# Kernel optimization log

Measured on AMD Instinct MI355X. Metric: run time of the kernel, lower is better.

## Reference

```python
"""Hybrid autoregressive decoder trunk: one layer, one inference step for a prompt group and a sample group sharing the same weights.

Layer (pre-norm, adaLN-modulated by a per-sequence vector c):
  h  = RMSNorm(x) * (1 + scale1) + shift1
  z  = h @ W_in, with columns partitioned into an NSA head group (8 heads) and a retention head group (8 heads)
  x  = x + gate1 * (concat(NSA(z_nsa), Retention(z_ret)) @ W_out)
  h2 = RMSNorm(x) * (1 + scale2) + shift2
  x  = x + gate2 * ConvFFN(h2)      (up-proj -> causal depthwise conv width 3 on the gate branch -> SiLU gate -> down-proj)
  y  = RMSNorm_final(x)
NSA = compressed-block branch + gathered top-k selected-block branch + sliding-window branch, each with its own K/V,
combined by sigmoid gates; a T5 relative-position bias table (32 buckets x 8 heads, shared by all layers) is added to
all NSA logits. Retention = RetNet multi-scale decay, chunkwise recurrent form, rotary q/k, per-head group norm, swish gate.

Inputs:
  x_prompt (BATCH, SEQ, D_MODEL), x_sample (DEC_BATCH, DEC_SEQ, D_MODEL)
  cache_cmp_kv (DEPTH, N_POOL, PAGE_SIZE, 2, N_KV, HEAD_DIM)   paged K/V rows of the compressed branch
  cache_slc_kv (DEPTH, N_POOL, PAGE_SIZE, 2, N_KV, HEAD_DIM)   paged K/V rows of the selected branch
  state_win_kv (DEPTH, DEC_BATCH, min(WINDOW, PAST_LEN), 2, N_KV, HEAD_DIM)  sliding-window K/V buffer
  state_ret (DEPTH, DEC_BATCH, N_RET_HEADS, RET_DK, RET_DV)    retention state
  state_conv (DEPTH, DEC_BATCH, CONV_W - 1, D_FF)              last up-projected gate rows of the ConvFFN
  page_table (DEC_BATCH, N_PAGES) int32, N_PAGES = PAST_LEN // PAGE_SIZE
  c_prompt (BATCH, D_MODEL), c_sample (DEC_BATCH, D_MODEL), then the weights.
Output tuple:
  y_prompt (BATCH, SEQ, D_MODEL), y_sample (DEC_BATCH, DEC_SEQ, D_MODEL),
  new_cmp_kv_prompt (DEPTH, BATCH, SEQ, 2, N_KV, HEAD_DIM), new_cmp_kv_sample (DEPTH, DEC_BATCH, DEC_SEQ, 2, N_KV, HEAD_DIM),
  new_slc_kv_prompt (DEPTH, BATCH, SEQ, 2, N_KV, HEAD_DIM), new_slc_kv_sample (DEPTH, DEC_BATCH, DEC_SEQ, 2, N_KV, HEAD_DIM),
  new_win_kv_prompt (DEPTH, BATCH, min(WINDOW, SEQ), 2, N_KV, HEAD_DIM),
  new_win_kv_sample (DEPTH, DEC_BATCH, min(WINDOW, PAST_LEN + DEC_SEQ), 2, N_KV, HEAD_DIM),
  new_ret_prompt (DEPTH, BATCH, N_RET_HEADS, RET_DK, RET_DV), new_ret_sample (DEPTH, DEC_BATCH, N_RET_HEADS, RET_DK, RET_DV),
  new_conv_prompt (DEPTH, BATCH, CONV_W - 1, D_FF), new_conv_sample (DEPTH, DEC_BATCH, CONV_W - 1, D_FF)
"""
import math, functools
import jax, jax.numpy as jnp
from jax import lax
import numpy as np

D_MODEL = 1024
BATCH = 1
SEQ = 16384
DEPTH = 1
DEC_BATCH = 32
DEC_SEQ = 1
PAST_LEN = 16384
PAGE_SIZE = 128

HEAD_DIM = 64
N_NSA_HEADS = 8
N_KV = 2
N_RET_HEADS = 8
RET_DK = 64
RET_DV = 64
D_NSA = N_NSA_HEADS * HEAD_DIM
D_RET = N_RET_HEADS * RET_DV
D_MIX = D_NSA + D_RET
CMP_BLOCK = 32
CMP_STRIDE = 16
CMP_HID = 128
SLC_BLOCK = 64
N_SEL = 16
WINDOW = 512
Q_BLOCK = 128
RET_CHUNK = 128
N_BUCKETS = 32
REL_MAX_DIST = 1024
D_FF = 2816
CONV_W = 3
RMS_EPS = 1e-6
GN_EPS = 1e-5
ROPE_BASE = 10000.0
NEG_INF = -1e30
FORCE_SCORE = 1e4
SPLITS = (D_NSA, 2 * N_KV * HEAD_DIM, 2 * N_KV * HEAD_DIM, 2 * N_KV * HEAD_DIM, 3 * N_NSA_HEADS, N_RET_HEADS * RET_DK, N_RET_HEADS * RET_DK, D_RET, D_RET)
D_IN = D_NSA + 6 * N_KV * HEAD_DIM + 3 * N_NSA_HEADS + 2 * N_RET_HEADS * RET_DK + 2 * D_RET


def rmsnorm(x, g):
    xf = x.astype(jnp.float32)
    y = xf * lax.rsqrt(jnp.mean(xf * xf, axis=-1, keepdims=True) + RMS_EPS)
    return (y * g).astype(x.dtype)


def adaln(c, w, b):
    mod = jax.nn.silu(c) @ w + b
    return [m[:, None, :] for m in jnp.split(mod, 6, axis=-1)]


def rel_bucket(dist):
    n = jnp.maximum(dist, 0)
    max_exact = N_BUCKETS // 2
    nf = jnp.maximum(n, 1).astype(jnp.float32)
    large = max_exact + (jnp.log(nf / max_exact) / math.log(REL_MAX_DIST / max_exact) * (N_BUCKETS - max_exact)).astype(jnp.int32)
    return jnp.where(n < max_exact, n, jnp.minimum(large, N_BUCKETS - 1))


def head_bias(dist, table):
    tq, n = dist.shape
    b = jnp.take(table, rel_bucket(dist), axis=0)
    return b.reshape(tq, n, N_KV, N_NSA_HEADS // N_KV).transpose(2, 3, 0, 1)


def masked_softmax(s, mask):
    s = jnp.where(mask, s.astype(jnp.float32), NEG_INF)
    return jax.nn.softmax(s, axis=-1) * mask


def rope(x, pos):
    half = x.shape[-1] // 2
    inv = ROPE_BASE ** (-jnp.arange(half, dtype=jnp.float32) / half)
    ang = pos.astype(jnp.float32)[:, None] * inv[None, :]
    cos, sin = jnp.cos(ang)[None, :, None, :], jnp.sin(ang)[None, :, None, :]
    x1, x2 = x[..., :half].astype(jnp.float32), x[..., half:].astype(jnp.float32)
    return jnp.concatenate([x1 * cos - x2 * sin, x1 * sin + x2 * cos], axis=-1).astype(x.dtype)


def split_projection(hn, w_in):
    B, T = hn.shape[:2]
    cuts = [int(v) for v in np.cumsum(SPLITS)[:-1]]
    q_a, kv_c, kv_s, kv_w, gt, q_r, k_r, v_r, g_r = jnp.split(hn @ w_in, cuts, axis=-1)
    kvs = lambda a: a.reshape(B, T, 2, N_KV, HEAD_DIM)
    gates = jax.nn.sigmoid(gt.astype(jnp.float32)).reshape(B, T, 3, N_NSA_HEADS).astype(hn.dtype)
    return (q_a.reshape(B, T, N_NSA_HEADS, HEAD_DIM), kvs(kv_c), kvs(kv_s), kvs(kv_w), gates,
            q_r.reshape(B, T, N_RET_HEADS, RET_DK), k_r.reshape(B, T, N_RET_HEADS, RET_DK),
            v_r.reshape(B, T, N_RET_HEADS, RET_DV), g_r)


def compress(k, pe, w1, w2):
    B, L, G, dh = k.shape
    kc = k.reshape(B, L // CMP_STRIDE, CMP_STRIDE, G, dh)
    lo = jnp.einsum('bnlgd,ldh->bngh', kc, w1[:CMP_STRIDE])
    hi = jnp.einsum('bnlgd,ldh->bngh', kc, w1[CMP_STRIDE:])
    pe_term = jnp.einsum('ld,ldh->h', pe, w1)
    hid = jax.nn.gelu(lo[:, :-1] + hi[:, 1:] + pe_term)
    return jnp.einsum('bngh,he->bnge', hid, w2)


def cmp_to_slc(imp, ns):
    nc = imp.shape[-1]
    r = SLC_BLOCK // CMP_STRIDE
    pad = [(0, 0)] * (imp.ndim - 1) + [(1, r * ns - nc)]
    pp = jnp.pad(imp, pad)
    return pp[..., :r * ns].reshape(*imp.shape[:-1], ns, r).sum(-1) + pp[..., r::r]


def nsa_attend(q, t_pos, kcmp, vcmp, ks_blk, vs_blk, kw, vw, w_pos, gates, table):
    B, Tq = q.shape[:2]
    G, R = N_KV, N_NSA_HEADS // N_KV
    qg = q.reshape(B, Tq, G, R, HEAD_DIM) * (HEAD_DIM ** -0.5)
    nc = kcmp.shape[1]
    c_end = CMP_STRIDE * jnp.arange(nc) + (CMP_BLOCK - 1)
    d_c = t_pos[:, None] - c_end[None, :]
    s_c = jnp.einsum('btgrd,bngd->bgrtn', qg, kcmp) + head_bias(d_c, table)
    p_c = masked_softmax(s_c, d_c >= 0)
    o_c = jnp.einsum('bgrtn,bngd->btgrd', p_c.astype(vcmp.dtype), vcmp)
    ns = ks_blk.shape[1]
    n_sel = min(N_SEL, ns)
    imp = cmp_to_slc(p_c.sum(axis=2), ns)
    blk = jnp.arange(ns)
    cur = t_pos // SLC_BLOCK
    valid = blk[None, :] * SLC_BLOCK <= t_pos[:, None]
    forced = (blk[None, :] == 0) | (blk[None, :] == cur[:, None]) | (blk[None, :] == cur[:, None] - 1)
    score = jnp.where(valid, jnp.where(forced, FORCE_SCORE, imp), NEG_INF)
    _, idx = lax.top_k(score, n_sel)
    b_i = jnp.arange(B)[:, None, None, None]
    g_i = jnp.arange(G)[None, :, None, None]
    k_sel = ks_blk[b_i, idx, :, g_i]
    v_sel = vs_blk[b_i, idx, :, g_i]
    s_pos = idx[..., None] * SLC_BLOCK + jnp.arange(SLC_BLOCK)
    d_s = t_pos[None, None, :, None, None] - s_pos
    bias_s = jnp.moveaxis(table.reshape(N_BUCKETS, G, R)[rel_bucket(d_s), g_i[..., None]], -1, 2)
    s_s = jnp.einsum('btgrd,bgtkld->bgrtkl', qg, k_sel) + bias_s
    p_s = masked_softmax(s_s.reshape(B, G, R, Tq, -1), (d_s >= 0).reshape(B, G, 1, Tq, -1)).reshape(s_s.shape)
    o_s = jnp.einsum('bgrtkl,bgtkld->btgrd', p_s.astype(v_sel.dtype), v_sel)
    d_w = t_pos[:, None] - w_pos[None, :]
    s_w = jnp.einsum('btgrd,bsgd->bgrts', qg, kw) + head_bias(d_w, table)
    p_w = masked_softmax(s_w, (d_w >= 0) & (d_w <= WINDOW) & (w_pos >= 0)[None, :])
    o_w = jnp.einsum('bgrts,bsgd->btgrd', p_w.astype(vw.dtype), vw)
    g = gates.reshape(B, Tq, 3, G, R, 1)
    o = g[:, :, 0] * o_c + g[:, :, 1] * o_s + g[:, :, 2] * o_w
    return o.reshape(B, Tq, D_NSA)


def nsa_prompt(q_a, kv_c, kv_s, kv_w, gates, lp, table):
    B, S = q_a.shape[:2]
    kcmp = compress(kv_c[:, :, 0], lp['cmp_pe_k'], lp['w_cmp1_k'], lp['w_cmp2_k'])
    vcmp = compress(kv_c[:, :, 1], lp['cmp_pe_v'], lp['w_cmp1_v'], lp['w_cmp2_v'])
    ks_blk = kv_s[:, :, 0].reshape(B, S // SLC_BLOCK, SLC_BLOCK, N_KV, HEAD_DIM)
    vs_blk = kv_s[:, :, 1].reshape(B, S // SLC_BLOCK, SLC_BLOCK, N_KV, HEAD_DIM)
    kw_pad = jnp.pad(kv_w, ((0, 0), (WINDOW, 0), (0, 0), (0, 0), (0, 0)))

    def one_block(i):
        start = i * Q_BLOCK
        qb = lax.dynamic_slice_in_dim(q_a, start, Q_BLOCK, axis=1)
        gb = lax.dynamic_slice_in_dim(gates, start, Q_BLOCK, axis=1)
        kwb = lax.dynamic_slice_in_dim(kw_pad, start, Q_BLOCK + WINDOW, axis=1)
        t_pos = start + jnp.arange(Q_BLOCK)
        w_pos = start - WINDOW + jnp.arange(Q_BLOCK + WINDOW)
        return nsa_attend(qb, t_pos, kcmp, vcmp, ks_blk, vs_blk, kwb[:, :, 0], kwb[:, :, 1], w_pos, gb, table)

    o = lax.map(one_block, jnp.arange(S // Q_BLOCK))
    return jnp.moveaxis(o, 0, 1).reshape(B, S, D_NSA), kv_w[:, -WINDOW:]


def nsa_sample(q_a, kv_c, kv_s, kv_w, gates, lp, table, cache_c, cache_s, win_buf, page_table):
    B, T = q_a.shape[:2]
    P = page_table.shape[1] * PAGE_SIZE
    L = P + T
    Lp = -(-L // SLC_BLOCK) * SLC_BLOCK
    t_pos = P + jnp.arange(T)

    def full_rows(cache, new):
        past = cache[page_table].reshape(B, P, 2, N_KV, HEAD_DIM)
        rows = jnp.concatenate([past, new.astype(past.dtype)], axis=1)
        return jnp.pad(rows, ((0, 0), (0, Lp - L), (0, 0), (0, 0), (0, 0)))

    c_rows = full_rows(cache_c, kv_c)
    s_rows = full_rows(cache_s, kv_s)
    kcmp = compress(c_rows[:, :, 0], lp['cmp_pe_k'], lp['w_cmp1_k'], lp['w_cmp2_k'])
    vcmp = compress(c_rows[:, :, 1], lp['cmp_pe_v'], lp['w_cmp1_v'], lp['w_cmp2_v'])
    ks_blk = s_rows[:, :, 0].reshape(B, Lp // SLC_BLOCK, SLC_BLOCK, N_KV, HEAD_DIM)
    vs_blk = s_rows[:, :, 1].reshape(B, Lp // SLC_BLOCK, SLC_BLOCK, N_KV, HEAD_DIM)
    win = jnp.concatenate([win_buf.astype(kv_w.dtype), kv_w], axis=1)
    w_pos = P - win_buf.shape[1] + jnp.arange(win.shape[1])
    o = nsa_attend(q_a, t_pos, kcmp, vcmp, ks_blk, vs_blk, win[:, :, 0], win[:, :, 1], w_pos, gates, table)
    return o, win[:, -WINDOW:]


def retention_scan(q, k, v, s0, chunk):
    B, T, H, dk = q.shape
    dv = v.shape[-1]
    n_ch = T // chunk
    log_g = jnp.log1p(-jnp.exp2(-5.0 - jnp.arange(H, dtype=jnp.float32)))
    n = jnp.arange(chunk, dtype=jnp.float32)
    diff = n[:, None] - n[None, :]
    decay_in = jnp.where(diff >= 0, jnp.exp(jnp.maximum(diff, 0.0)[None] * log_g[:, None, None]), 0.0)
    decay_q = jnp.exp((n[None, :] + 1.0) * log_g[:, None]).T[None, :, :, None]
    decay_k = jnp.exp((chunk - 1.0 - n)[None, :] * log_g[:, None]).T[None, :, :, None]
    decay_c = jnp.exp(chunk * log_g)[None, :, None, None]

    def to_chunks(a):
        return jnp.moveaxis(a.astype(jnp.float32).reshape(B, n_ch, chunk, H, a.shape[-1]), 1, 0)

    def step(s, inp):
        qc, kc, vc = inp
        att = jnp.einsum('bnhd,bmhd->bhnm', qc, kc) * decay_in
        o = jnp.einsum('bhnm,bmhe->bnhe', att, vc) + jnp.einsum('bnhd,bhde->bnhe', qc, s) * decay_q
        s = s * decay_c + jnp.einsum('bmhd,bmhe->bhde', kc * decay_k, vc)
        return s, o

    s, o = lax.scan(step, s0.astype(jnp.float32), (to_chunks(q), to_chunks(k), to_chunks(v)))
    return jnp.moveaxis(o, 0, 1).reshape(B, T, H, dv), s


def retention_group(q, k, v, g, pos, s0, chunk, gn_g):
    B, T = q.shape[:2]
    q = rope(q, pos)
    k = rope(k, pos) * (RET_DK ** -0.5)
    o, s = retention_scan(q, k, v, s0, chunk)
    mu = jnp.mean(o, axis=-1, keepdims=True)
    var = jnp.mean(jnp.square(o - mu), axis=-1, keepdims=True)
    o = ((o - mu) * lax.rsqrt(var + GN_EPS)).reshape(B, T, D_RET) * gn_g
    return (jax.nn.silu(g.astype(jnp.float32)) * o).astype(g.dtype), s


def conv_ffn(hn, buf, w_up, conv_w, conv_b, w_down):
    T = hn.shape[1]
    a_g, a_v = jnp.split(hn @ w_up, 2, axis=-1)
    ext = jnp.concatenate([buf.astype(a_g.dtype), a_g], axis=1)
    conv = conv_b
    for j in range(CONV_W):
        conv = conv + conv_w[j] * ext[:, j:j + T]
    h = jax.nn.silu(conv) * a_v
    return h @ w_down, ext[:, T:]


def decoder_layer(x, c, lp, table, pos, nsa_mixer, ret_state, ret_chunk, conv_buf):
    sh1, sc1, gt1, sh2, sc2, gt2 = adaln(c, lp['w_ada'], lp['b_ada'])
    hn = rmsnorm(x, lp['norm_mix_g']) * (1 + sc1) + sh1
    q_a, kv_c, kv_s, kv_w, gates, q_r, k_r, v_r, g_r = split_projection(hn, lp['w_in'])
    o_a, win_new = nsa_mixer(q_a, kv_c, kv_s, kv_w, gates)
    o_r, ret_new = retention_group(q_r, k_r, v_r, g_r, pos, ret_state, ret_chunk, lp['ret_gn_g'])
    x = x + gt1 * (jnp.concatenate([o_a, o_r.astype(o_a.dtype)], axis=-1) @ lp['w_out'])
    hn2 = rmsnorm(x, lp['norm_ffn_g']) * (1 + sc2) + sh2
    f, conv_new = conv_ffn(hn2, conv_buf, lp['w_up'], lp['conv_w'], lp['conv_b'], lp['w_down'])
    x = x + gt2 * f
    return x, kv_c, kv_s, win_new, ret_new, conv_new


def setup_inputs(seed: int = 0) -> dict:
    key = jax.random.key(seed)
    ks = jax.random.split(key, 32)
    n_pages = PAST_LEN // PAGE_SIZE
    n_pool = (5 * DEC_BATCH * n_pages + 3) // 4
    win_buf = min(WINDOW, PAST_LEN)
    nrm = lambda k, shape, s: jax.random.normal(k, shape, jnp.float32) * s
    page_table = jax.random.permutation(ks[7], n_pool)[:DEC_BATCH * n_pages].reshape(DEC_BATCH, n_pages).astype(jnp.int32)
    return {
        'x_prompt': nrm(ks[0], (BATCH, SEQ, D_MODEL), 1.0),
        'x_sample': nrm(ks[1], (DEC_BATCH, DEC_SEQ, D_MODEL), 1.0),
        'cache_cmp_kv': nrm(ks[2], (DEPTH, n_pool, PAGE_SIZE, 2, N_KV, HEAD_DIM), 1.0),
        'cache_slc_kv': nrm(ks[3], (DEPTH, n_pool, PAGE_SIZE, 2, N_KV, HEAD_DIM), 1.0),
        'state_win_kv': nrm(ks[4], (DEPTH, DEC_BATCH, win_buf, 2, N_KV, HEAD_DIM), 1.0),
        'state_ret': nrm(ks[5], (DEPTH, DEC_BATCH, N_RET_HEADS, RET_DK, RET_DV), 0.5),
        'state_conv': nrm(ks[6], (DEPTH, DEC_BATCH, CONV_W - 1, D_FF), 1.0),
        'page_table': page_table,
        'c_prompt': nrm(ks[8], (BATCH, D_MODEL), 1.0),
        'c_sample': nrm(ks[9], (DEC_BATCH, D_MODEL), 1.0),
        'w_ada': nrm(ks[10], (DEPTH, D_MODEL, 6 * D_MODEL), 0.5 * D_MODEL ** -0.5),
        'b_ada': nrm(ks[11], (DEPTH, 6 * D_MODEL), 0.02),
        'norm_mix_g': 1.0 + nrm(ks[12], (DEPTH, D_MODEL), 0.05),
        'w_in': nrm(ks[13], (DEPTH, D_MODEL, D_IN), D_MODEL ** -0.5),
        'cmp_pe_k': nrm(ks[14], (DEPTH, CMP_BLOCK, HEAD_DIM), 0.5),
        'cmp_pe_v': nrm(ks[15], (DEPTH, CMP_BLOCK, HEAD_DIM), 0.5),
        'w_cmp1_k': nrm(ks[16], (DEPTH, CMP_BLOCK, HEAD_DIM, CMP_HID), (CMP_BLOCK * HEAD_DIM) ** -0.5),
        'w_cmp1_v': nrm(ks[17], (DEPTH, CMP_BLOCK, HEAD_DIM, CMP_HID), (CMP_BLOCK * HEAD_DIM) ** -0.5),
        'w_cmp2_k': nrm(ks[18], (DEPTH, CMP_HID, HEAD_DIM), CMP_HID ** -0.5),
        'w_cmp2_v': nrm(ks[19], (DEPTH, CMP_HID, HEAD_DIM), CMP_HID ** -0.5),
        'rel_bias_table': nrm(ks[20], (N_BUCKETS, N_NSA_HEADS), 0.5),
        'ret_gn_g': 1.0 + nrm(ks[21], (DEPTH, D_RET), 0.05),
        'w_out': nrm(ks[22], (DEPTH, D_MIX, D_MODEL), D_MIX ** -0.5),
        'norm_ffn_g': 1.0 + nrm(ks[23], (DEPTH, D_MODEL), 0.05),
        'w_up': nrm(ks[24], (DEPTH, D_MODEL, 2 * D_FF), D_MODEL ** -0.5),
        'conv_w': nrm(ks[25], (DEPTH, CONV_W, D_FF), CONV_W ** -0.5),
        'conv_b': nrm(ks[26], (DEPTH, D_FF), 0.02),
        'w_down': nrm(ks[27], (DEPTH, D_FF, D_MODEL), D_FF ** -0.5),
        'final_g': 1.0 + nrm(ks[28], (D_MODEL,), 0.05),
    }


def reference(x_prompt, x_sample, cache_cmp_kv, cache_slc_kv, state_win_kv, state_ret, state_conv, page_table,
              c_prompt, c_sample, w_ada, b_ada, norm_mix_g, w_in, cmp_pe_k, cmp_pe_v, w_cmp1_k, w_cmp1_v,
              w_cmp2_k, w_cmp2_v, rel_bias_table, ret_gn_g, w_out, norm_ffn_g, w_up, conv_w, conv_b, w_down, final_g):
    B, S = x_prompt.shape[:2]
    T = x_sample.shape[1]
    P = page_table.shape[1] * PAGE_SIZE
    xp, xs = x_prompt, x_sample
    cmp_p, cmp_s, slc_p, slc_s, win_p, win_s, ret_p, ret_s, conv_p, conv_s = [], [], [], [], [], [], [], [], [], []
    for l in range(DEPTH):
        lp = {'w_ada': w_ada[l], 'b_ada': b_ada[l], 'norm_mix_g': norm_mix_g[l], 'w_in': w_in[l],
              'cmp_pe_k': cmp_pe_k[l], 'cmp_pe_v': cmp_pe_v[l], 'w_cmp1_k': w_cmp1_k[l], 'w_cmp1_v': w_cmp1_v[l],
              'w_cmp2_k': w_cmp2_k[l], 'w_cmp2_v': w_cmp2_v[l], 'ret_gn_g': ret_gn_g[l], 'w_out': w_out[l],
              'norm_ffn_g': norm_ffn_g[l], 'w_up': w_up[l], 'conv_w': conv_w[l], 'conv_b': conv_b[l], 'w_down': w_down[l]}
        xp, a0, a1, a2, a3, a4 = decoder_layer(
            xp, c_prompt, lp, rel_bias_table, jnp.arange(S),
            functools.partial(nsa_prompt, lp=lp, table=rel_bias_table),
            jnp.zeros((B, N_RET_HEADS, RET_DK, RET_DV), jnp.float32), min(RET_CHUNK, S),
            jnp.zeros((B, CONV_W - 1, D_FF), xp.dtype))
        xs, b0, b1, b2, b3, b4 = decoder_layer(
            xs, c_sample, lp, rel_bias_table, P + jnp.arange(T),
            functools.partial(nsa_sample, lp=lp, table=rel_bias_table, cache_c=cache_cmp_kv[l],
                              cache_s=cache_slc_kv[l], win_buf=state_win_kv[l], page_table=page_table),
            state_ret[l], T, state_conv[l])
        cmp_p.append(a0); slc_p.append(a1); win_p.append(a2); ret_p.append(a3); conv_p.append(a4)
        cmp_s.append(b0); slc_s.append(b1); win_s.append(b2); ret_s.append(b3); conv_s.append(b4)
    y_prompt = rmsnorm(xp, final_g)
    y_sample = rmsnorm(xs, final_g)
    return (y_prompt, y_sample, jnp.stack(cmp_p), jnp.stack(cmp_s), jnp.stack(slc_p), jnp.stack(slc_s),
            jnp.stack(win_p), jnp.stack(win_s), jnp.stack(ret_p), jnp.stack(ret_s), jnp.stack(conv_p), jnp.stack(conv_s))
```

## Files before the change

### kernel.hip

```cpp
#include <hip/hip_runtime.h>
#include <cstdio>
#include <cstdint>

#ifndef DBG_SKIP_MIX
#define DBG_SKIP_MIX 0
#endif
#ifndef DBG_NO_NSA
#define DBG_NO_NSA 0
#endif
#ifndef PROBE_DUP
#define PROBE_DUP -1
#endif
#ifndef MK_ONE_LAUNCH
#define MK_ONE_LAUNCH 1
#endif

#define LAS __attribute__((address_space(3)))
typedef unsigned short bf16_t;
typedef short bf16x8 __attribute__((ext_vector_type(8)));
typedef float f32x4 __attribute__((ext_vector_type(4)));
typedef float f32x2 __attribute__((ext_vector_type(2)));
typedef float f32x16 __attribute__((ext_vector_type(16)));
typedef unsigned u32x4 __attribute__((ext_vector_type(4)));
typedef unsigned u32x2 __attribute__((ext_vector_type(2)));

constexpr int SEQ = 16384, DM = 1024, NB = 32, DFF = 2816, NZ = 3584  , PAST = 16384;
constexpr int MROWS = SEQ + NB;
constexpr size_t O_YP = 0, O_YS = 16777216, O_CMP_P = 16809984, O_CMP_S = 21004288, O_SLC_P = 21012480, O_SLC_S = 25206784,
                 O_WIN_P = 25214976, O_WIN_S = 25346048, O_RET_P = 29540352, O_RET_S = 29573120, O_CONV_P = 30621696, O_CONV_S = 30627328, O_END = 30807552;
constexpr int ZC_QA = 0, ZC_KVC = 512, ZC_KVS = 768, ZC_KVW = 1024, ZC_QR = 1280, ZC_KR = 1792, ZC_VR = 2304, ZC_GR = 2816, ZC_GT = 3328;

constexpr size_t al256(size_t x) { return (x + 255) & ~(size_t)255; }
constexpr size_t WS_BAR = 0;
constexpr size_t WS_MODP = 16384;
constexpr size_t WS_MOD = WS_MODP + al256((size_t)8 * 33 * 6144 * 4);
constexpr size_t WS_ROPE = WS_MOD + al256((size_t)33 * 6144 * 4);
constexpr size_t WS_BIAS = WS_ROPE + al256((size_t)2 * 16385 * 32 * 4);
constexpr size_t WS_WIN_T = WS_BIAS + al256((size_t)8 * 1032 * 4);
constexpr size_t WS_WOUT_T = WS_WIN_T + (size_t)NZ * 1024 * 2;
constexpr size_t WS_WUP_T = WS_WOUT_T + (size_t)1024 * 1024 * 2;
constexpr size_t WS_WDN_T = WS_WUP_T + (size_t)5632 * 1024 * 2;
constexpr size_t WS_W1T = WS_WDN_T + (size_t)1024 * 2816 * 2;
constexpr size_t WS_W2T = WS_W1T + (size_t)2 * 128 * 2048 * 2;
constexpr size_t WS_PET = WS_W2T + (size_t)2 * 64 * 128 * 2;
constexpr size_t WS_HN = WS_PET + 8192;
constexpr size_t WS_QA = WS_HN + (size_t)(SEQ + 256) * 1024 * 2;
constexpr size_t WS_KVC = WS_QA + (size_t)SEQ * 512 * 2;
constexpr size_t WS_KVS = WS_KVC + (size_t)SEQ * 256 * 2;
constexpr size_t WS_KVW = WS_KVS + (size_t)SEQ * 256 * 2;
constexpr size_t WS_QR = WS_KVW + (size_t)SEQ * 256 * 2;
constexpr size_t WS_KR = WS_QR + (size_t)SEQ * 512 * 2;
constexpr size_t WS_VR = WS_KR + (size_t)SEQ * 512 * 2;
constexpr size_t WS_GR = WS_VR + (size_t)SEQ * 512 * 2;
constexpr size_t WS_GATES = WS_GR + (size_t)SEQ * 512 * 2;
constexpr size_t WS_ZS = WS_GATES + (size_t)SEQ * 24 * 4;
constexpr size_t WS_UC = WS_ZS + (size_t)NB * NZ * 4;
constexpr size_t WS_SC = WS_UC + (size_t)128 * 8 * 4096 * 4;
constexpr size_t WS_MIX = WS_SC + (size_t)128 * 8 * 4096 * 4;
constexpr size_t WS_X1 = WS_MIX + (size_t)(SEQ + 256) * 1024 * 2;
constexpr size_t WS_HN2 = WS_X1 + (size_t)(SEQ + 32) * 1024 * 4;
constexpr size_t WS_AG = WS_HN2 + (size_t)(SEQ + 256) * 1024 * 2;
constexpr size_t WS_AV = WS_AG + (size_t)SEQ * DFF * 2;
constexpr size_t WS_H = WS_AV + (size_t)SEQ * DFF * 2;
constexpr size_t WS_AGS = WS_H + (size_t)SEQ * DFF * 2;
constexpr size_t WS_AVS = WS_AGS + (size_t)NB * DFF * 4;
constexpr size_t WS_HS = WS_AVS + (size_t)NB * DFF * 4;
constexpr size_t WS_KCMP = WS_HS + (size_t)NB * DFF * 2;
constexpr size_t WS_VST = WS_KCMP + (size_t)2 * 1024 * 128 * 2;
constexpr size_t WS_OW = WS_VST + (size_t)2 * 64 * SEQ * 2;
constexpr size_t WS_KCMPS = WS_OW + (size_t)SEQ * 512 * 4;
constexpr size_t WS_KBM = WS_KCMPS + (size_t)NB * 2 * 1024 * 128 * 2;
constexpr size_t WS_KCM = WS_KBM + 2048;
constexpr size_t WS_OC = WS_KBM + 4096;
constexpr size_t WS_END = WS_OC + (size_t)SEQ * 512 * 4;

struct Params {
    const float *x_p, *x_s, *cache_c, *cache_s, *st_win, *st_ret, *st_conv; const int* page_tab;
    const float *c_p, *c_s, *w_ada, *b_ada, *g_mix, *w_in, *pe_k, *pe_v, *w1_k, *w1_v, *w2_k, *w2_v, *table, *gn_g, *w_out, *g_ffn, *w_up, *conv_w, *conv_b, *w_down, *g_fin;
    float* out; unsigned char* ws; long long ph_lo, ph_hi;
};

typedef __bf16 bf16v2_t __attribute__((ext_vector_type(2)));
__device__ __forceinline__ unsigned cvt_pk_bf16(float lo, float hi) { const f32x2 v = {lo, hi}; const bf16v2_t b = __builtin_convertvector(v, bf16v2_t); return __builtin_bit_cast(unsigned, b); }
__device__ __forceinline__ bf16_t f2bf(float f) { unsigned u = __float_as_uint(f); u += 0x7FFFu + ((u >> 16) & 1u); return (bf16_t)(u >> 16); }
__device__ __forceinline__ float bf2f(bf16_t b) { return __uint_as_float(((unsigned)b) << 16); }
__device__ __forceinline__ float wave_sum(float v) {
#pragma unroll
    for (int o = 32; o >= 1; o >>= 1) v += __shfl_xor(v, o);
    return v;
}
__device__ __forceinline__ float sigmoidf_(float x) { return 1.0f / (1.0f + __expf(-x)); }

#define XB_TMO      128
#define XB_XCNT(j)  (256  + 64 * (j))
#define XB_XSUB(j)  (1280 + 64 * (j))
#define XB_XGEN(j)  (2304 + 64 * (j))
#define XB_TOP      3328
#define XB_TOPGEN   3392
#define XCD_BAR_WORDS 3456
#define XB_SPIN_CAP (1u << 18)
__device__ __forceinline__ unsigned xb_ld(unsigned* p)              { return __hip_atomic_load(p, __ATOMIC_RELAXED, __HIP_MEMORY_SCOPE_AGENT); }
__device__ __forceinline__ unsigned xb_add(unsigned* p, unsigned v) { return __hip_atomic_fetch_add(p, v, __ATOMIC_RELAXED, __HIP_MEMORY_SCOPE_AGENT); }
__device__ __forceinline__ unsigned xb_xcc_id() { return (unsigned)__builtin_amdgcn_s_getreg((3 << 11) | 20) & 0xFu; }
#define XB_SPIN(cond, bar) do { unsigned _sp = 0; while (cond) { __builtin_amdgcn_s_sleep(1); \
    if ((++_sp & 255u) == 0u) { if (xb_ld(&(bar)[XB_TMO])) break; if (_sp > XB_SPIN_CAP) { atomicAdd(&(bar)[XB_TMO], 1u); break; } } } } while (0)
struct XcdBarrier { unsigned* bar; unsigned x; volatile LAS unsigned* st; };
__device__ __forceinline__ XcdBarrier xcd_barrier_post(unsigned* bar, volatile LAS unsigned* st) {
    XcdBarrier b; b.bar = bar; b.x = xb_xcc_id(); b.st = st;
    if (threadIdx.x == 0) (void)xb_add(&bar[XB_XCNT(b.x)], 1u);
    return b;
}
__device__ __forceinline__ void xcd_barrier_complete(unsigned* bar, unsigned x, unsigned& nloc, unsigned& nx) {
    const unsigned G = gridDim.x * gridDim.y * gridDim.z;
    unsigned sum, cnt, mine, sp = 0u;
    for (;;) {
        sum = 0u; cnt = 0u; mine = 0u;
#pragma unroll
        for (unsigned j = 0; j < 16; ++j) { const unsigned c = xb_ld(&bar[XB_XCNT(j)]); sum += c; cnt += (c > 0u) ? 1u : 0u; mine = (j == x) ? c : mine; }
        if (sum == G) break;
        __builtin_amdgcn_s_sleep(1);
        if ((++sp & 255u) == 0u) { if (xb_ld(&bar[XB_TMO])) break; if (sp > XB_SPIN_CAP) { atomicAdd(&bar[XB_TMO], 1u); break; } }
    }
    nloc = mine > 0u ? mine : 1u; nx = cnt > 0u ? cnt : 1u;
}
__device__ __forceinline__ void xcd_barrier(const XcdBarrier& b) {
    asm volatile("s_waitcnt vmcnt(0)" ::: "memory");
    __syncthreads();
    if (threadIdx.x == 0) {
        unsigned* bar = b.bar;
        __builtin_amdgcn_s_waitcnt(0);
        unsigned nloc = b.st[0], nx = b.st[1];
        if (nloc == 0u) { xcd_barrier_complete(bar, b.x, nloc, nx); b.st[0] = nloc; b.st[1] = nx; }
        const unsigned old = xb_add(&bar[XB_XSUB(b.x)], 1u);
        const unsigned gen = old / nloc;
        if (old + 1u == (gen + 1u) * nloc) {
            __builtin_amdgcn_fence(__ATOMIC_RELEASE, "agent");
            asm volatile("s_waitcnt vmcnt(0)" ::: "memory");
            const unsigned og = xb_add(&bar[XB_TOP], 1u);
            const unsigned tg = og / nx;
            if (og + 1u == (tg + 1u) * nx) xb_add(&bar[XB_TOPGEN], 1u);
            else XB_SPIN(xb_ld(&bar[XB_TOPGEN]) == tg, bar);
            __builtin_amdgcn_fence(__ATOMIC_ACQUIRE, "agent");
            xb_add(&bar[XB_XGEN(b.x)], 1u);
            asm volatile("s_waitcnt vmcnt(0)" ::: "memory");
        } else {
            XB_SPIN(xb_ld(&bar[XB_XGEN(b.x)]) == gen, bar);
            __builtin_amdgcn_fence(__ATOMIC_ACQUIRE, "agent");
            asm volatile("s_waitcnt vmcnt(0)" ::: "memory");
        }
    }
    __syncthreads();
}

namespace pg8 {
constexpr int BM = 256, BK = 64, HALF = 128, HTB = HALF * BK * 2, STAGE_BYTES = 8 * HTB, NXCD = 8, WGM = 8;
__host__ __device__ __forceinline__ int lds_byte(int r, int c) { const int st = (r >> 4) * 2 + (c >> 5), rr = r & 15, cc = c & 31, ob = rr * 64 + cc * 2; return st * 1024 + (ob ^ (((ob >> 9) & 1) << 5)); }
__host__ __device__ __forceinline__ void stage_rc(int b, int& R, int& C) { const int st = b / 1024, sb = b % 1024, swz = sb ^ (((sb >> 9) & 1) << 5); R = (st >> 1) * 16 + swz / 64; C = (st & 1) * 32 + (swz % 64) / 2; }
__host__ __device__ __forceinline__ int perm32(int rho) { const int n = rho >> 4, i = rho & 15; return 8 * (i >> 2) + 4 * n + (i & 3); }
struct Unit { int pm, pn; };
struct Gemm { const bf16_t* A; const bf16_t* Bt; int M, N, K; };
struct StaticOrder {
    int nM, nN, nwg, G, c;
    __host__ __device__ void init(int M, int N, int G_, int c_) { nM = M / BM; nN = N / BM; nwg = nM * nN; G = G_; c = c_; }
    __host__ __device__ bool next(int i, Unit& u) const {
        const long L = (long)i * G + c; if (L >= nwg) return false;
        int wgid = (int)L; { const int q = nwg / NXCD, r = nwg % NXCD, xcd = wgid % NXCD, off = wgid / NXCD; wgid = (xcd < r ? xcd * (q + 1) : r * (q + 1) + (xcd - r) * q) + off; }
        const int nig = WGM * nN, gid = wgid / nig, fm = gid * WGM, gsz = (nM - fm) < WGM ? (nM - fm) : WGM;
        u.pm = fm + ((wgid % nig) % gsz); u.pn = (wgid % nig) / gsz; return true;
    }
    __device__ __forceinline__ void a_ready(const Unit&) const {}
    __device__ __forceinline__ void done(const Unit&) const {}
};
template <class Epi, class Sched, bool ALIGN_EPI = false, bool SP2 = false>
__device__ __forceinline__ void gemm_phase(LAS unsigned char* lds, const Gemm g, const Sched& S, const Epi& E) {
    const int tid = threadIdx.x, wid = __builtin_amdgcn_readfirstlane(tid >> 6), lane = tid & 63, wr = wid >> 2, wc = wid & 3, fr = lane & 15, fq = lane >> 4;
    const int K = g.K, nt = K / BK;
    unsigned voffA[2], voffB[2];
#pragma unroll
    for (int i = 0; i < 2; ++i) { int R, C; stage_rc(tid * 16 + i * 8192, R, C); const int Rb = Epi::PERM ? ((R & ~31) + perm32(R & 31)) : R;
        voffA[i] = (unsigned)(R * K + C) * 2u; voffB[i] = (unsigned)(Rb * K + C) * 2u; }
    const size_t kstep = (size_t)(BK * 2);
    const size_t hstep = (size_t)HALF * K * 2;
    const size_t tstep = 2 * hstep;
    const unsigned ldsw = (unsigned)wid * 1024u;
    const int aoff = lds_byte(wr * 64 + fr, fq * 8), boff = lds_byte(wc * 32 + fr, fq * 8);
#define PG8_SA(b, h) (((b) * 2 + (h)) * HTB)
#define PG8_SB(b, h) ((4 + (b) * 2 + (h)) * HTB)
#define PG8_STAGE(bufoff, gbase, voff) do { _Pragma("unroll") for (int _i = 0; _i < 2; ++_i) \
        __builtin_amdgcn_global_load_lds((const unsigned*)((const char*)(gbase) + (voff)[_i]), (LAS unsigned*)(lds + (bufoff) + ldsw + _i * 8192), 16, 0, 0); } while (0)
#define PG8_LDA(dst, b, h) do { _Pragma("unroll") for (int m = 0; m < 4; ++m) _Pragma("unroll") for (int k = 0; k < 2; ++k) dst[m][k] = *(const LAS bf16x8*)(lds + PG8_SA(b, h) + aoff + m * 2048 + k * 1024); } while (0)
#define PG8_LDB(dst, b, h) do { _Pragma("unroll") for (int n = 0; n < 2; ++n) _Pragma("unroll") for (int k = 0; k < 2; ++k) dst[n][k] = *(const LAS bf16x8*)(lds + PG8_SB(b, h) + boff + n * 2048 + k * 1024); } while (0)
#define PG8_MMA(ai, bj, At, Bt) do { __builtin_amdgcn_s_setprio(1); _Pragma("unroll") for (int m = 0; m < 4; ++m) _Pragma("unroll") for (int n = 0; n < 2; ++n) _Pragma("unroll") for (int k = 0; k < 2; ++k) \
        acc[ai][bj][m][n] = __builtin_amdgcn_mfma_f32_16x16x32_bf16(Bt[n][k], At[m][k], acc[ai][bj][m][n], 0, 0, 0); __builtin_amdgcn_s_setprio(0); } while (0)
#define PG8_WAIT_V(n) asm volatile("s_waitcnt vmcnt(" #n ")" ::: "memory")
#define PG8_WAIT_L(n) asm volatile("s_waitcnt lgkmcnt(" #n ")" ::: "memory")
#define PG8_BAR __builtin_amdgcn_s_barrier()
#define PG8_SCHED __builtin_amdgcn_sched_barrier(0)
    Unit cur, nxt; int ui = 0;
    if (!S.next(0, cur)) return;
    f32x4 acc[2][2][4][2];
#pragma unroll
    for (int a = 0; a < 2; ++a)
#pragma unroll
        for (int b = 0; b < 2; ++b)
#pragma unroll
            for (int m = 0; m < 4; ++m)
#pragma unroll
                for (int n = 0; n < 2; ++n) acc[a][b][m][n] = (f32x4){0.f, 0.f, 0.f, 0.f};
    bf16x8 At[4][2], B0[2][2], B1[2][2];
    const char* cA = (const char*)g.A + (size_t)cur.pm * tstep; const char* cB = (const char*)g.Bt + (size_t)cur.pn * tstep;
    S.a_ready(cur);
    if constexpr (SP2) {
        PG8_STAGE(PG8_SB(0, 0), cB, voffB); PG8_STAGE(PG8_SB(0, 1), cB + hstep, voffB); PG8_STAGE(PG8_SA(0, 0), cA, voffA); PG8_STAGE(PG8_SA(0, 1), cA + hstep, voffA);
        if (wr == 1) PG8_BAR;
        PG8_WAIT_V(2); PG8_BAR;
        PG8_STAGE(PG8_SB(1, 0), cB + kstep, voffB); PG8_STAGE(PG8_SA(1, 0), cA + kstep, voffA); PG8_STAGE(PG8_SB(1, 1), cB + hstep + kstep, voffB);
        PG8_WAIT_V(6); PG8_BAR;
    } else {
        PG8_STAGE(PG8_SB(0, 0), cB, voffB); PG8_STAGE(PG8_SA(0, 0), cA, voffA); PG8_STAGE(PG8_SB(0, 1), cB + hstep, voffB); PG8_STAGE(PG8_SA(0, 1), cA + hstep, voffA);
        if (wr == 1) PG8_BAR;
        PG8_WAIT_V(4); PG8_BAR;
        PG8_STAGE(PG8_SB(1, 0), cB + kstep, voffB); PG8_STAGE(PG8_SA(1, 0), cA + kstep, voffA); PG8_STAGE(PG8_SB(1, 1), cB + hstep + kstep, voffB);
        PG8_WAIT_V(6); PG8_BAR;
    }
    for (;;) {
        const bool has_next = S.next(ui + 1, nxt);
        const char* nA = has_next ? (const char*)g.A + (size_t)nxt.pm * tstep : cA; const char* nB = has_next ? (const char*)g.Bt + (size_t)nxt.pn * tstep : cB;
        for (int t = 0; t < nt; t += 2) {
            const bool last = (t == nt - 2);
            const char* a1 = cA + (size_t)(t + 1) * kstep;
            const char* a2 = last ? nA : cA + (size_t)(t + 2) * kstep; const char* b2 = last ? nB : cB + (size_t)(t + 2) * kstep;
            const char* a3 = a2 + kstep; const char* b3 = b2 + kstep;
            if (last && has_next) S.a_ready(nxt);
            if constexpr (SP2) {
            PG8_LDB(B0, 0, 0); PG8_LDB(B1, 0, 1); PG8_SCHED; PG8_LDA(At, 0, 0); PG8_STAGE(PG8_SA(1, 1), a1 + hstep, voffA);
            PG8_WAIT_V(8); PG8_WAIT_L(0); PG8_BAR; PG8_MMA(0, 0, At, B0); PG8_MMA(0, 1, At, B1); PG8_BAR; PG8_SCHED;
            PG8_LDA(At, 0, 1); PG8_STAGE(PG8_SB(0, 0), b2, voffB); PG8_STAGE(PG8_SB(0, 1), b2 + hstep, voffB); PG8_STAGE(PG8_SA(0, 0), a2, voffA);
            PG8_WAIT_V(8); PG8_WAIT_L(0); PG8_BAR; PG8_MMA(1, 0, At, B0); PG8_MMA(1, 1, At, B1); PG8_BAR; PG8_SCHED;
            PG8_LDB(B0, 1, 0); PG8_LDB(B1, 1, 1); PG8_SCHED; PG8_LDA(At, 1, 0); PG8_STAGE(PG8_SA(0, 1), a2 + hstep, voffA);
            PG8_WAIT_V(8); PG8_WAIT_L(0); PG8_BAR; PG8_MMA(0, 0, At, B0); PG8_MMA(0, 1, At, B1); PG8_BAR; PG8_SCHED;
            PG8_LDA(At, 1, 1); PG8_STAGE(PG8_SB(1, 0), b3, voffB); PG8_STAGE(PG8_SB(1, 1), b3 + hstep, voffB); PG8_STAGE(PG8_SA(1, 0), a3, voffA);
            PG8_WAIT_V(8); PG8_WAIT_L(0); PG8_BAR; PG8_MMA(1, 0, At, B0); PG8_MMA(1, 1, At, B1); PG8_BAR; PG8_SCHED;
            } else {
            PG8_LDB(B0, 0, 0); PG8_SCHED; PG8_LDA(At, 0, 0); PG8_STAGE(PG8_SA(1, 1), a1 + hstep, voffA);
            PG8_WAIT_L(8); PG8_BAR; PG8_WAIT_L(0); PG8_MMA(0, 0, At, B0); PG8_BAR; PG8_SCHED;
            PG8_LDB(B1, 0, 1); PG8_STAGE(PG8_SB(0, 0), b2, voffB);
            PG8_BAR; PG8_WAIT_L(0); PG8_MMA(0, 1, At, B1); PG8_BAR;
            PG8_LDA(At, 0, 1); PG8_STAGE(PG8_SA(0, 0), a2, voffA);
            PG8_BAR; PG8_WAIT_L(0); PG8_MMA(1, 0, At, B0); PG8_BAR; PG8_SCHED;
            PG8_STAGE(PG8_SB(0, 1), b2 + hstep, voffB);
            PG8_WAIT_V(6); PG8_BAR; PG8_MMA(1, 1, At, B1); PG8_BAR;
            PG8_LDB(B0, 1, 0); PG8_SCHED; PG8_LDA(At, 1, 0); PG8_STAGE(PG8_SA(0, 1), a2 + hstep, voffA);
            PG8_WAIT_L(8); PG8_BAR; PG8_WAIT_L(0); PG8_MMA(0, 0, At, B0); PG8_BAR; PG8_SCHED;
            PG8_LDB(B1, 1, 1); PG8_STAGE(PG8_SB(1, 0), b3, voffB);
            PG8_BAR; PG8_WAIT_L(0); PG8_MMA(0, 1, At, B1); PG8_BAR;
            PG8_LDA(At, 1, 1); PG8_STAGE(PG8_SA(1, 0), a3, voffA);
            PG8_BAR; PG8_WAIT_L(0); PG8_MMA(1, 0, At, B0); PG8_BAR; PG8_SCHED;
            PG8_STAGE(PG8_SB(1, 1), b3 + hstep, voffB);
            PG8_WAIT_V(6); PG8_BAR; PG8_MMA(1, 1, At, B1); PG8_BAR;
            }
        }
        if constexpr (ALIGN_EPI) { if (wr == 0) PG8_BAR; }
        if constexpr (!Epi::AFTER_DRAIN) { E(acc, cur, wr, wc, fr, fq); S.done(cur); }
        if (!has_next) break;
#pragma unroll
        for (int a = 0; a < 2; ++a)
#pragma unroll
            for (int b = 0; b < 2; ++b)
#pragma unroll
                for (int m = 0; m < 4; ++m)
#pragma unroll
                    for (int n = 0; n < 2; ++n) acc[a][b][m][n] = (f32x4){0.f, 0.f, 0.f, 0.f};
        cur = nxt; cA = nA; cB = nB; ++ui;
        if constexpr (ALIGN_EPI) { if (wr == 1) PG8_BAR; }
    }
    PG8_WAIT_V(0);
    if constexpr (!ALIGN_EPI) { if (wr == 0) PG8_BAR; }
    PG8_BAR;
    if constexpr (Epi::AFTER_DRAIN) { E.fused(acc, cur, wr, wc, fr, fq, lds, wid, lane); S.done(cur); }
#undef PG8_SA
#undef PG8_SB
#undef PG8_STAGE
#undef PG8_LDA
#undef PG8_LDB
#undef PG8_MMA
#undef PG8_WAIT_V
#undef PG8_WAIT_L
#undef PG8_BAR
#undef PG8_SCHED
}
}

template <class F>
__device__ __forceinline__ void skinny32_unit(unsigned char* lds, const bf16_t* A, const bf16_t* Bt, int K, int n0, F&& f) {
    const int tid = threadIdx.x, wid = tid >> 6, lane = tid & 63, r = lane & 31, h = lane >> 5;
    const int kw = K >> 3, k0 = wid * kw;
    f32x16 acc;
#pragma unroll
    for (int i = 0; i < 16; ++i) acc[i] = 0.f;
    const bf16_t* ap = A + (size_t)r * K + k0 + 8 * h; const bf16_t* bp = Bt + (size_t)(n0 + r) * K + k0 + 8 * h;
    int ks = 0;
    for (; ks + 128 <= kw; ks += 128) {
        bf16x8 af[8], bf[8];
#pragma unroll
        for (int i = 0; i < 8; ++i) { af[i] = *(const bf16x8*)(ap + ks + 16 * i); bf[i] = *(const bf16x8*)(bp + ks + 16 * i); }
        __builtin_amdgcn_sched_barrier(0);
#pragma unroll
        for (int i = 0; i < 8; ++i) acc = __builtin_amdgcn_mfma_f32_32x32x16_bf16(af[i], bf[i], acc, 0, 0, 0);
    }
    if (ks < kw) {
        bf16x8 af[6], bf[6];
#pragma unroll
        for (int i = 0; i < 6; ++i) { const int kk = (ks + 16 * i < kw) ? ks + 16 * i : ks; af[i] = *(const bf16x8*)(ap + kk); bf[i] = *(const bf16x8*)(bp + kk); }
        __builtin_amdgcn_sched_barrier(0);
#pragma unroll
        for (int i = 0; i < 6; ++i) if (ks + 16 * i < kw) acc = __builtin_amdgcn_mfma_f32_32x32x16_bf16(af[i], bf[i], acc, 0, 0, 0);
    }
    float* red = (float*)lds;
#pragma unroll
    for (int i = 0; i < 16; ++i) { const int m = (i & 3) + 8 * (i >> 2) + 4 * h; red[wid * 1024 + m * 32 + r] = acc[i]; }
    __syncthreads();
    for (int e = tid; e < 1024; e += 512) { float s = 0.f;
#pragma unroll
        for (int w = 0; w < 8; ++w) s += red[w * 1024 + e];
        f(e >> 5, n0 + (e & 31), s); }
    __syncthreads();
}

__device__ __forceinline__ int map_win(int n) { return n < 1280 ? n : (n < 3328 ? n + 24 : (n < 3352 ? n - 2048 : -1)); }
struct TrDesc { const float* src; bf16_t* dst; int ldsrc, K, n0, k0, mode; };
__device__ __forceinline__ void tr_load(const TrDesc& d, float (&v)[8]) {
    const int tid = threadIdx.x, nn = tid & 63, kk0 = tid >> 6; const int n = d.n0 + nn; const int sc = (d.mode == 1) ? map_win(n) : n;
#pragma unroll
    for (int i = 0; i < 8; ++i) { const int kk = kk0 + 8 * i; v[i] = (sc >= 0) ? d.src[(size_t)(d.k0 + kk) * d.ldsrc + sc] : 0.f; }
}
__device__ __forceinline__ void tr_store(float* t, const TrDesc& d, const float (&v)[8]) {
    const int tid = threadIdx.x, nn = tid & 63, kk0 = tid >> 6;
#pragma unroll
    for (int i = 0; i < 8; ++i) t[nn * 65 + kk0 + 8 * i] = v[i];
    __syncthreads();
    const int r = tid >> 3, ks = (tid & 7) * 8; const float* row = t + r * 65 + ks;
    u32x4 w; w.x = cvt_pk_bf16(row[0], row[1]); w.y = cvt_pk_bf16(row[2], row[3]); w.z = cvt_pk_bf16(row[4], row[5]); w.w = cvt_pk_bf16(row[6], row[7]);
    *(u32x4*)(d.dst + (size_t)(d.n0 + r) * d.K + d.k0 + ks) = w;
    __syncthreads();
}
__device__ __forceinline__ void tr_unit(float* t, const float* src, int ldsrc, bf16_t* dst, int K, int n0, int k0, int mode) {
    const int tid = threadIdx.x, nn = tid & 63, kk0 = tid >> 6;
    const int n = n0 + nn; const int sc = (mode == 1) ? map_win(n) : n;
#pragma unroll
    for (int i = 0; i < 8; ++i) { const int kk = kk0 + 8 * i; t[nn * 65 + kk] = (sc >= 0) ? src[(size_t)(k0 + kk) * ldsrc + sc] : 0.f; }
    __syncthreads();
    const int r = tid >> 3, ks = (tid & 7) * 8; const float* row = t + r * 65 + ks;
    u32x4 w; w.x = cvt_pk_bf16(row[0], row[1]); w.y = cvt_pk_bf16(row[2], row[3]); w.z = cvt_pk_bf16(row[4], row[5]); w.w = cvt_pk_bf16(row[6], row[7]);
    *(u32x4*)(dst + (size_t)(n0 + r) * K + k0 + ks) = w;
    __syncthreads();
}

__device__ __forceinline__ TrDesc tr_desc(const Params& p, int list, int v) {
    unsigned char* ws = p.ws;
    bf16_t* WinT = (bf16_t*)(ws + WS_WIN_T); bf16_t* WoutT = (bf16_t*)(ws + WS_WOUT_T); bf16_t* WupT = (bf16_t*)(ws + WS_WUP_T); bf16_t* WdnT = (bf16_t*)(ws + WS_WDN_T);
    bf16_t* W1T = (bf16_t*)(ws + WS_W1T); bf16_t* W2T = (bf16_t*)(ws + WS_W2T);
    if (list == 0) {
        if (v < 896) return TrDesc{p.w_in, WinT, 3352, 1024, (v % 56) * 64, (v / 56) * 64, 1};
        if (v < 1024) { const int x = v - 896; const int kv = x >> 6, w = x & 63; return TrDesc{kv ? p.w1_v : p.w1_k, W1T + (size_t)kv * 128 * 2048, 128, 2048, (w & 1) * 64, (w >> 1) * 64, 0}; }
        const int x = v - 1024; const int kv = x >> 1, w = x & 1; return TrDesc{kv ? p.w2_v : p.w2_k, W2T + (size_t)kv * 64 * 128, 64, 128, 0, w * 64, 0};
    }
    if (list == 1) {
        if (v < 256) return TrDesc{p.w_out, WoutT, 1024, 1024, (v % 16) * 64, (v / 16) * 64, 0};
        const int x = v - 256; return TrDesc{p.w_up, WupT, 5632, 1024, (x % 88) * 64, (x / 88) * 64, 0};
    }
    return TrDesc{p.w_down, WdnT, 1024, 2816, (v % 16) * 64, (v / 16) * 64, 0};
}
__device__ __forceinline__ void tr_stream(const Params& p, unsigned char* lds, int list, int rank, int nranks) {
    const int n = (list == 0) ? 1028 : (list == 1 ? 1664 : 704);
    float* t = (float*)lds; int u = rank; float cur[8], nxt[8];
    if (u < n) { TrDesc dc = tr_desc(p, list, u); tr_load(dc, cur);
        for (;;) { const int un = u + nranks; const bool more = un < n; TrDesc dn = dc; if (more) { dn = tr_desc(p, list, un); tr_load(dn, nxt); }
            tr_store(t, dc, cur);
            if (!more) break;
#pragma unroll
            for (int i = 0; i < 8; ++i) cur[i] = nxt[i];
            dc = dn; u = un; } }
}
__device__ __forceinline__ int idle_rank(int nwg, int G, int bid, int& nranks) { const int R = nwg % G; if (R == 0) { nranks = G; return bid; } nranks = G - R; return bid >= R ? bid - R : -1; }
__device__ __forceinline__ void phase0(const Params& p, unsigned char* lds) {
    const int tid = threadIdx.x, G = gridDim.x, bid = blockIdx.x;
    unsigned char* ws = p.ws;
    bf16_t* WinT = (bf16_t*)(ws + WS_WIN_T); bf16_t* WoutT = (bf16_t*)(ws + WS_WOUT_T); bf16_t* WupT = (bf16_t*)(ws + WS_WUP_T); bf16_t* WdnT = (bf16_t*)(ws + WS_WDN_T);
    bf16_t* W1T = (bf16_t*)(ws + WS_W1T); bf16_t* W2T = (bf16_t*)(ws + WS_W2T);
    float* t = (float*)lds;
    constexpr int U_ADA = 96, U_WIN = 16 * 56, U_WOUT = 16 * 16, U_WUP = 16 * 88, U_WDN = 44 * 16, U_W1 = 2 * 32 * 2, U_W2 = 2 * 2, U_PE = 16;
    constexpr int B_ADA = 0, B_WIN = B_ADA + U_ADA, B_WOUT = B_WIN + U_WIN, B_WUP = B_WOUT + U_WOUT, B_WDN = B_WUP + U_WUP, B_W1 = B_WDN + U_WDN, B_W2 = B_W1 + U_W1, B_PE = B_W2 + U_W2, B_END = B_PE + U_PE;
    tr_stream(p, lds, 0, bid, G);
    for (int u = bid; u < B_END; u += G) {
        if (u >= B_WIN && u < B_PE) continue;
        if (u < B_WIN) {
            const int ks = u / 12, cc = u % 12; float* st = t;
            for (int i = tid; i < 33 * 128; i += 512) { const int row = i >> 7, k = i & 127; const float c = (row == 0) ? p.c_p[ks * 128 + k] : p.c_s[(size_t)(row - 1) * 1024 + ks * 128 + k]; st[i] = c / (1.0f + __expf(-c)); }
            __syncthreads();
            const int col = cc * 512 + tid; float acc[33];
#pragma unroll
            for (int r = 0; r < 33; ++r) acc[r] = 0.f;
            const float* wp = p.w_ada + (size_t)(ks * 128) * 6144 + col;
            for (int k0 = 0; k0 < 128; k0 += 8) { float wv[8];
#pragma unroll
                for (int u8 = 0; u8 < 8; ++u8) wv[u8] = wp[(size_t)(k0 + u8) * 6144];
                __builtin_amdgcn_sched_barrier(0);
#pragma unroll
                for (int u8 = 0; u8 < 8; ++u8)
#pragma unroll
                    for (int r = 0; r < 33; ++r) acc[r] += st[r * 128 + k0 + u8] * wv[u8]; }
            float* mp = (float*)(ws + WS_MODP) + (size_t)ks * 33 * 6144 + col;
#pragma unroll
            for (int r = 0; r < 33; ++r) mp[(size_t)r * 6144] = acc[r];
            __syncthreads();
        } else if (u < B_WOUT) { const int v = u - B_WIN; tr_unit(t, p.w_in, 3352, WinT, 1024, (v % 56) * 64, (v / 56) * 64, 1); }
        else if (u < B_WUP) { const int v = u - B_WOUT; tr_unit(t, p.w_out, 1024, WoutT, 1024, (v % 16) * 64, (v / 16) * 64, 0); }
        else if (u < B_WDN) { const int v = u - B_WUP; tr_unit(t, p.w_up, 5632, WupT, 1024, (v % 88) * 64, (v / 88) * 64, 0); }
        else if (u < B_W1) { const int v = u - B_WDN; tr_unit(t, p.w_down, 1024, WdnT, 2816, (v % 16) * 64, (v / 16) * 64, 0); }
        else if (u < B_W2) { const int v = u - B_W1; const int kv = v >> 6, w = v & 63; tr_unit(t, kv ? p.w1_v : p.w1_k, 128, W1T + (size_t)kv * 128 * 2048, 2048, (w & 1) * 64, (w >> 1) * 64, 0); }
        else if (u < B_PE) { const int v = u - B_W2; const int kv = v >> 1, w = v & 1; tr_unit(t, kv ? p.w2_v : p.w2_k, 64, W2T + (size_t)kv * 64 * 128, 128, 0, w * 64, 0); }
        else {
            const int kv = (u - B_PE) >> 3, sl = (u - B_PE) & 7; const float* pe = kv ? p.pe_v : p.pe_k; const float* w1 = kv ? p.w1_v : p.w1_k;
            const int hh = tid & 127, q = tid >> 7; float s = 0.f; const int kb = sl * 256 + q * 64;
            for (int k0 = kb; k0 < kb + 64; k0 += 16) { float wv[16], pv[16];
#pragma unroll
                for (int i = 0; i < 16; ++i) { wv[i] = w1[(size_t)(k0 + i) * 128 + hh]; pv[i] = pe[k0 + i]; }
#pragma unroll
                for (int i = 0; i < 16; ++i) s += pv[i] * wv[i]; }
            t[tid] = s; __syncthreads();
            if (tid < 128) ((float*)(ws + WS_PET))[(kv * 8 + sl) * 128 + tid] = t[tid] + t[tid + 128] + t[tid + 256] + t[tid + 384];
            __syncthreads();
        }
    }
    const int gt = bid * 512 + tid, GT = G * 512;
    if (gt < 2) ((unsigned*)(ws + WS_KCM))[gt] = 0u;
    {
        float* rc = (float*)(ws + WS_ROPE); float* rs = rc + (size_t)16385 * 32;
        for (int i = gt; i < 16385 * 32; i += GT) { const int pos = i >> 5, j = i & 31;
            const float inv = powf(10000.0f, -(float)j / 32.0f); const float ang = (float)pos * inv;
            const double a = (double)ang; const double k = rint(a * 0.15915494309189535); const double rr = a - k * 6.283185307179586;
            const float r = (float)rr; rc[i] = cosf(r); rs[i] = sinf(r); }
    }
    {
        float* bl = (float*)(ws + WS_BIAS);
        for (int i = gt; i < 8 * 1025; i += GT) { const int hh = i / 1025, n = i % 1025; int b;
            if (n < 16) b = n; else { const float v = logf((float)n / 16.0f) / 4.1588830833596715f * 16.0f; b = 16 + (int)v; if (b > 31) b = 31; }
            bl[hh * 1032 + n] = p.table[b * 8 + hh]; }
        if (gt < 8) { float m = -1e30f; for (int b = 0; b < 32; ++b) m = fmaxf(m, p.table[b * 8 + gt]); bl[gt * 1032 + 1025] = m; }
    }
    {
        bf16_t* mix = (bf16_t*)(ws + WS_MIX);
#if DBG_SKIP_MIX
        for (int i = gt; i < SEQ * 128; i += GT) { const int row = i >> 7, c8 = i & 127; unsigned hsh = (unsigned)(row * 2654435761u) ^ (unsigned)(c8 * 40503u); hsh ^= hsh >> 13; hsh *= 0x5bd1e995u; hsh ^= hsh >> 15; const unsigned v = 0x3e803e80u + (hsh & 0xffu) * 0x00010001u + ((hsh & 0x100u) << 7) + ((hsh & 0x200u) << 22); *(u32x4*)(mix + (size_t)row * 1024 + c8 * 8) = (u32x4){v, v ^ 0x80000000u, v + 0x00100010u, v ^ 0x00008000u}; }
#endif
        if (DBG_NO_NSA) for (int i = gt; i < (SEQ + NB) * 64; i += GT) { const int row = i >> 6, c8 = i & 63; *(u32x4*)(mix + (size_t)row * 1024 + c8 * 8) = (u32x4){0u, 0u, 0u, 0u}; }
    }
    {
        for (int i = gt; i < NB * DFF; i += GT) { const int b = i / DFF, c = i % DFF; p.out[O_CONV_S + (size_t)b * 2 * DFF + c] = p.st_conv[(size_t)b * 2 * DFF + DFF + c]; }
    }
    {
        const f32x4* src = (const f32x4*)p.st_win; f32x4* dst = (f32x4*)(p.out + O_WIN_S);
        for (int i = gt; i < NB * 511 * 64; i += GT) { const int b = i / (511 * 64), rem = i % (511 * 64); dst[(size_t)b * 512 * 64 + rem] = src[(size_t)b * 512 * 64 + 64 + rem]; }
    }
}

__device__ __forceinline__ void norm_row_store(const float* xr, const float* sA, const float* sB, bf16_t* dst, int lane) {
    f32x4 v[4]; float ss = 0.f;
#pragma unroll
    for (int j = 0; j < 4; ++j) { v[j] = *(const f32x4*)(xr + lane * 4 + 256 * j); ss += v[j][0] * v[j][0] + v[j][1] * v[j][1] + v[j][2] * v[j][2] + v[j][3] * v[j][3]; }
    ss = wave_sum(ss); const float rstd = rsqrtf(ss * (1.0f / 1024.0f) + 1e-6f);
#pragma unroll
    for (int j = 0; j < 4; ++j) { const int c = lane * 4 + 256 * j; const f32x4 a = *(const f32x4*)(sA + c), b = *(const f32x4*)(sB + c);
        u32x2 w; w.x = cvt_pk_bf16(v[j][0] * rstd * a[0] + b[0], v[j][1] * rstd * a[1] + b[1]); w.y = cvt_pk_bf16(v[j][2] * rstd * a[2] + b[2], v[j][3] * rstd * a[3] + b[3]);
        *(u32x2*)(dst + c) = w; }
}
__device__ __forceinline__ void build_mod_partial(const Params& p, float* sA, float* sB, int modrow, const float* gvec) {
    const float* mp = (const float*)(p.ws + WS_MODP);
    for (int c = threadIdx.x; c < 1024; c += 512) { float sc = p.b_ada[1024 + c], sh = p.b_ada[c];
#pragma unroll
        for (int ks = 0; ks < 8; ++ks) { const float* q = mp + ((size_t)ks * 33 + modrow) * 6144; sc += q[1024 + c]; sh += q[c]; }
        sA[c] = gvec[c] * (1.0f + sc); sB[c] = sh; }
}
__device__ __forceinline__ void phase1(const Params& p, unsigned char* lds) {
    const int tid = threadIdx.x, wid = tid >> 6, lane = tid & 63, G = gridDim.x, bid = blockIdx.x;
    float* sA = (float*)lds; float* sB = sA + 1024;
    bf16_t* HN = (bf16_t*)(p.ws + WS_HN);
    bool built = false;
    for (int u = bid; u < 256 + NB; u += G) {
        if (u < 256) {
            if (!built) { build_mod_partial(p, sA, sB, 0, p.g_mix); __syncthreads(); built = true; }
            for (int i = 0; i < 8; ++i) { const int row = u * 64 + wid * 8 + i; norm_row_store(p.x_p + (size_t)row * 1024, sA, sB, HN + (size_t)row * 1024, lane); }
        } else {
            __syncthreads(); const int b = u - 256; build_mod_partial(p, sA, sB, 1 + b, p.g_mix); __syncthreads(); built = false;
            if (wid == 0) norm_row_store(p.x_s + (size_t)b * 1024, sA, sB, HN + (size_t)(SEQ + b) * 1024, lane);
            __syncthreads();
        }
    }
    const float* mp = (const float*)(p.ws + WS_MODP); float* mod = (float*)(p.ws + WS_MOD);
    for (int i = bid * 512 + tid; i < 33 * 6144; i += G * 512) { float s = p.b_ada[i % 6144];
#pragma unroll
        for (int ks = 0; ks < 8; ++ks) s += mp[(size_t)ks * 33 * 6144 + i];
        mod[i] = s; }
}

struct EpiWin {
    static constexpr bool PERM = false, AFTER_DRAIN = false;
    unsigned char* ws; float* out;
    __device__ __forceinline__ void operator()(const f32x4 (&acc)[2][2][4][2], const pg8::Unit& u, int wr, int wc, int fr, int fq) const {
        const int pn = u.pn; const int row0 = u.pm * 256 + wr * 64 + fr; const int cb = wc * 32 + 4 * fq;
        if (pn == 13) {
            if (wc == 0) { float* gts = (float*)(ws + WS_GATES);
#pragma unroll
                for (int ai = 0; ai < 2; ++ai)
#pragma unroll
                    for (int m = 0; m < 4; ++m) { const int row = row0 + ai * 128 + m * 16;
#pragma unroll
                        for (int n = 0; n < 2; ++n) { const int c = n * 16 + 4 * fq; if (c < 24) { const f32x4 v = acc[ai][0][m][n];
                            *(f32x4*)(gts + (size_t)row * 24 + c) = (f32x4){sigmoidf_(v[0]), sigmoidf_(v[1]), sigmoidf_(v[2]), sigmoidf_(v[3])}; } } } }
            return;
        }
        bf16_t* bdst; int ld; float sc = 1.f; float* fdst = nullptr; int rmin = 0;
        if (pn < 2) { bdst = (bf16_t*)(ws + WS_QA) + pn * 256; ld = 512; sc = 0.125f; }
        else if (pn == 2) { bdst = (bf16_t*)(ws + WS_KVC); ld = 256; fdst = out + O_CMP_P; }
        else if (pn == 3) { bdst = (bf16_t*)(ws + WS_KVS); ld = 256; fdst = out + O_SLC_P; }
        else if (pn == 4) { bdst = (bf16_t*)(ws + WS_KVW); ld = 256; fdst = out + O_WIN_P - (size_t)15872 * 256; rmin = 15872; }
        else if (pn < 7) { bdst = (bf16_t*)(ws + WS_QR) + (pn - 5) * 256; ld = 512; }
        else if (pn < 9) { bdst = (bf16_t*)(ws + WS_KR) + (pn - 7) * 256; ld = 512; }
        else if (pn < 11) { bdst = (bf16_t*)(ws + WS_VR) + (pn - 9) * 256; ld = 512; }
        else { bdst = (bf16_t*)(ws + WS_GR) + (pn - 11) * 256; ld = 512; }
#pragma unroll
        for (int ai = 0; ai < 2; ++ai)
#pragma unroll
            for (int m = 0; m < 4; ++m) { const int row = row0 + ai * 128 + m * 16;
#pragma unroll
                for (int bj = 0; bj < 2; ++bj)
#pragma unroll
                    for (int n = 0; n < 2; ++n) { const int c = cb + bj * 128 + n * 16; const f32x4 v = acc[ai][bj][m][n];
                        u32x2 w; w.x = cvt_pk_bf16(v[0] * sc, v[1] * sc); w.y = cvt_pk_bf16(v[2] * sc, v[3] * sc);
                        *(u32x2*)(bdst + (size_t)row * ld + c) = w;
                        if (fdst != nullptr && row >= rmin) *(f32x4*)(fdst + (size_t)row * 256 + c) = v; } }
    }
};
__device__ __forceinline__ void phase2(const Params& p, unsigned char* lds) {
    const int G = gridDim.x, bid = blockIdx.x;
    const bf16_t* HN = (const bf16_t*)(p.ws + WS_HN); const bf16_t* WinT = (const bf16_t*)(p.ws + WS_WIN_T);
    {
        pg8::Gemm g{HN, WinT, SEQ, NZ, 1024}; pg8::StaticOrder S; S.init(SEQ, NZ, G, bid);
        EpiWin E{p.ws, p.out};
        pg8::gemm_phase<EpiWin, pg8::StaticOrder, true, true>((LAS unsigned char*)lds, g, S, E);
    }
    __syncthreads();
    float* zs = (float*)(p.ws + WS_ZS); float* out = p.out;
    for (int u = G - 1 - bid; u < NZ / 32; u += G) {
        skinny32_unit(lds, HN + (size_t)SEQ * 1024, WinT, 1024, u * 32, [&](int m, int n, float v) {
            zs[(size_t)m * NZ + n] = v;
            if (n >= ZC_KVC && n < ZC_KVS) out[O_CMP_S + (size_t)m * 256 + (n - ZC_KVC)] = v;
            else if (n >= ZC_KVS && n < ZC_KVW) out[O_SLC_S + (size_t)m * 256 + (n - ZC_KVS)] = v;
            else if (n >= ZC_KVW && n < ZC_QR) out[O_WIN_S + ((size_t)m * 512 + 511) * 256 + (n - ZC_KVW)] = v;
        });
    }
    { int nr; const int rk = idle_rank((SEQ / 256) * (NZ / 256), G, bid, nr); if (rk >= 0) tr_stream(p, lds, 1, rk, nr); }
}


__device__ __forceinline__ float log2_gamma(int h) { return log1pf(-exp2f(-5.0f - (float)h)) * 1.4426950408889634f; }

__device__ __forceinline__ void ret_uc_unit(const Params& p, unsigned char* lds, int c, int h) {
    int tid_op = threadIdx.x; asm volatile("" : "+v"(tid_op));
    const int tid = tid_op, wid = tid >> 6, lane = tid & 63;
    bf16_t* KT = (bf16_t*)lds;
    bf16_t* VT = KT + 64 * 136;
    const bf16_t* KR = (const bf16_t*)(p.ws + WS_KR); const bf16_t* VR = (const bf16_t*)(p.ws + WS_VR);
    const float* rc = (const float*)(p.ws + WS_ROPE); const float* rs = rc + (size_t)16385 * 32;
    const float l2g = log2_gamma(h);
    {
        const int m = tid & 127, jq = tid >> 7; const int tok = c * 128 + m;
        const bf16x8 x1 = *(const bf16x8*)(KR + (size_t)tok * 512 + h * 64 + jq * 8), x2 = *(const bf16x8*)(KR + (size_t)tok * 512 + h * 64 + 32 + jq * 8);
        const float sc = 0.125f * exp2f(-(float)m * l2g);
#pragma unroll
        for (int e = 0; e < 8; ++e) { const int j = jq * 8 + e; const float cs = rc[(size_t)tok * 32 + j], sn = rs[(size_t)tok * 32 + j];
            const float a = bf2f((bf16_t)x1[e]), b = bf2f((bf16_t)x2[e]);
            KT[j * 136 + m] = f2bf((a * cs - b * sn) * sc); KT[(j + 32) * 136 + m] = f2bf((a * sn + b * cs) * sc); }
        const bf16x8 v0 = *(const bf16x8*)(VR + (size_t)tok * 512 + h * 64 + jq * 16), v1 = *(const bf16x8*)(VR + (size_t)tok * 512 + h * 64 + jq * 16 + 8);
#pragma unroll
        for (int e = 0; e < 8; ++e) { VT[(jq * 16 + e) * 136 + m] = (bf16_t)v0[e]; VT[(jq * 16 + 8 + e) * 136 + m] = (bf16_t)v1[e]; }
    }
    __syncthreads();
    if (wid < 4) {
        const int r = lane & 31, hh = lane >> 5, dk0 = (wid >> 1) * 32, dv0 = (wid & 1) * 32;
        f32x16 acc;
#pragma unroll
        for (int i = 0; i < 16; ++i) acc[i] = 0.f;
#pragma unroll
        for (int ks = 0; ks < 8; ++ks) { const bf16x8 a = *(const bf16x8*)(KT + (dk0 + r) * 136 + ks * 16 + 8 * hh), b = *(const bf16x8*)(VT + (dv0 + r) * 136 + ks * 16 + 8 * hh);
            acc = __builtin_amdgcn_mfma_f32_32x32x16_bf16(a, b, acc, 0, 0, 0); }
        const float g127 = exp2f(127.0f * l2g);
        float* uc = (float*)(p.ws + WS_UC) + ((size_t)c * 8 + h) * 4096;
#pragma unroll
        for (int i = 0; i < 16; ++i) { const int dk = dk0 + (i & 3) + 8 * (i >> 2) + 4 * hh; uc[dk * 64 + dv0 + r] = acc[i] * g127; }
    }
    __syncthreads();
}

__device__ __forceinline__ void ret_scan(const Params& p, int item  ) {
    const int h = item >> 10; const float dc = exp2f(128.0f * log2_gamma(h));
    const f32x4* uc = (const f32x4*)(p.ws + WS_UC) + item; f32x4* sc = (f32x4*)(p.ws + WS_SC) + item;
    f32x4 s = (f32x4){0.f, 0.f, 0.f, 0.f};
    for (int c0 = 0; c0 < 128; c0 += 8) { f32x4 u[8];
#pragma unroll
        for (int i = 0; i < 8; ++i) u[i] = uc[(size_t)(c0 + i) * 8192];
#pragma unroll
        for (int i = 0; i < 8; ++i) { sc[(size_t)(c0 + i) * 8192] = s; s = s * dc + u[i]; } }
    ((f32x4*)(p.out + O_RET_P))[item] = s;
}

__device__ __forceinline__ void ret_sample_wave(const Params& p, int b, int h, int lane) {
    const float* zs = (const float*)(p.ws + WS_ZS) + (size_t)b * NZ;
    const float* rc = (const float*)(p.ws + WS_ROPE) + (size_t)16384 * 32; const float* rs = rc + (size_t)16385 * 32;
    const float gam = exp2f(log2_gamma(h));
    const int j = lane & 31; const float cs = rc[j], sn = rs[j];
    const float q1 = zs[ZC_QR + h * 64 + j], q2 = zs[ZC_QR + h * 64 + 32 + j], k1 = zs[ZC_KR + h * 64 + j], k2 = zs[ZC_KR + h * 64 + 32 + j];
    const float qd = (lane < 32) ? (q1 * cs - q2 * sn) : (q1 * sn + q2 * cs);
    const float kd = ((lane < 32) ? (k1 * cs - k2 * sn) : (k1 * sn + k2 * cs)) * 0.125f;
    const float v = zs[ZC_VR + h * 64 + lane];
    const float* s0 = p.st_ret + ((size_t)b * 8 + h) * 4096; float* so = p.out + O_RET_S + ((size_t)b * 8 + h) * 4096;
    float o = 0.f;
    for (int dk = 0; dk < 64; ++dk) { const float kk = __shfl(kd, dk), qq = __shfl(qd, dk); const float s = gam * s0[dk * 64 + lane] + kk * v; so[dk * 64 + lane] = s; o += qq * s; }
    const float mu = wave_sum(o) * (1.0f / 64.0f); const float d = o - mu; const float var = wave_sum(d * d) * (1.0f / 64.0f);
    const float g = zs[ZC_GR + h * 64 + lane]; const float y = d * rsqrtf(var + 1e-5f) * p.gn_g[h * 64 + lane] * (g / (1.0f + __expf(-g)));
    ((bf16_t*)(p.ws + WS_MIX))[(size_t)(SEQ + b) * 1024 + 512 + h * 64 + lane] = f2bf(y);
}

__device__ __forceinline__ void ret_out_unit(const Params& p, unsigned char* lds, int c, int hp) {
    int tid_op = threadIdx.x; asm volatile("" : "+v"(tid_op));
    const int tid = tid_op, wid = tid >> 6, lane = tid & 63;
    constexpr int HB = 63488;
    const bf16_t* QR = (const bf16_t*)(p.ws + WS_QR); const bf16_t* KR = (const bf16_t*)(p.ws + WS_KR); const bf16_t* VR = (const bf16_t*)(p.ws + WS_VR);
    const float* rc = (const float*)(p.ws + WS_ROPE); const float* rs = rc + (size_t)16385 * 32;
    for (int hl = 0; hl < 2; ++hl) {
        const int h = hp * 2 + hl; const float l2g = log2_gamma(h);
        bf16_t* Qs = (bf16_t*)(lds + hl * HB); bf16_t* Ks = Qs + 128 * 72; bf16_t* VT = Ks + 128 * 72; bf16_t* ST = VT + 64 * 136;
        const int m = tid & 127, jq = tid >> 7; const int tok = c * 128 + m;
        const float qs = exp2f((float)m * l2g), ks_ = 0.125f * exp2f(-(float)m * l2g);
        float cs[8], sn[8];
#pragma unroll
        for (int e = 0; e < 8; ++e) { cs[e] = rc[(size_t)tok * 32 + jq * 8 + e]; sn[e] = rs[(size_t)tok * 32 + jq * 8 + e]; }
        {
            const bf16x8 x1 = *(const bf16x8*)(QR + (size_t)tok * 512 + h * 64 + jq * 8), x2 = *(const bf16x8*)(QR + (size_t)tok * 512 + h * 64 + 32 + jq * 8);
            u32x4 w1, w2; float o1[8], o2[8];
#pragma unroll
            for (int e = 0; e < 8; ++e) { const float a = bf2f((bf16_t)x1[e]), b = bf2f((bf16_t)x2[e]); o1[e] = (a * cs[e] - b * sn[e]) * qs; o2[e] = (a * sn[e] + b * cs[e]) * qs; }
            w1.x = cvt_pk_bf16(o1[0], o1[1]); w1.y = cvt_pk_bf16(o1[2], o1[3]); w1.z = cvt_pk_bf16(o1[4], o1[5]); w1.w = cvt_pk_bf16(o1[6], o1[7]);
            w2.x = cvt_pk_bf16(o2[0], o2[1]); w2.y = cvt_pk_bf16(o2[2], o2[3]); w2.z = cvt_pk_bf16(o2[4], o2[5]); w2.w = cvt_pk_bf16(o2[6], o2[7]);
            *(u32x4*)(Qs + m * 72 + jq * 8) = w1; *(u32x4*)(Qs + m * 72 + 32 + jq * 8) = w2;
        }
        {
            const bf16x8 x1 = *(const bf16x8*)(KR + (size_t)tok * 512 + h * 64 + jq * 8), x2 = *(const bf16x8*)(KR + (size_t)tok * 512 + h * 64 + 32 + jq * 8);
            u32x4 w1, w2; float o1[8], o2[8];
#pragma unroll
            for (int e = 0; e < 8; ++e) { const float a = bf2f((bf16_t)x1[e]), b = bf2f((bf16_t)x2[e]); o1[e] = (a * cs[e] - b * sn[e]) * ks_; o2[e] = (a * sn[e] + b * cs[e]) * ks_; }
            w1.x = cvt_pk_bf16(o1[0], o1[1]); w1.y = cvt_pk_bf16(o1[2], o1[3]); w1.z = cvt_pk_bf16(o1[4], o1[5]); w1.w = cvt_pk_bf16(o1[6], o1[7]);
            w2.x = cvt_pk_bf16(o2[0], o2[1]); w2.y = cvt_pk_bf16(o2[2], o2[3]); w2.z = cvt_pk_bf16(o2[4], o2[5]); w2.w = cvt_pk_bf16(o2[6], o2[7]);
            *(u32x4*)(Ks + m * 72 + jq * 8) = w1; *(u32x4*)(Ks + m * 72 + 32 + jq * 8) = w2;
        }
        {
            const bf16x8 v0 = *(const bf16x8*)(VR + (size_t)tok * 512 + h * 64 + jq * 16), v1 = *(const bf16x8*)(VR + (size_t)tok * 512 + h * 64 + jq * 16 + 8);
#pragma unroll
            for (int e = 0; e < 8; ++e) { VT[(jq * 16 + e) * 136 + m] = (bf16_t)v0[e]; VT[(jq * 16 + 8 + e) * 136 + m] = (bf16_t)v1[e]; }
        }
        {
            const float gam = exp2f(l2g); const float* sc = (const float*)(p.ws + WS_SC) + ((size_t)c * 8 + h) * 4096;
            const int dk = tid >> 3, dvq = tid & 7; const f32x4 a = *(const f32x4*)(sc + dk * 64 + dvq * 8), b = *(const f32x4*)(sc + dk * 64 + dvq * 8 + 4);
#pragma unroll
            for (int e = 0; e < 4; ++e) { ST[(dvq * 8 + e) * 72 + dk] = f2bf(a[e] * gam); ST[(dvq * 8 + 4 + e) * 72 + dk] = f2bf(b[e] * gam); }
        }
    }
    __syncthreads();
    {
        const int hl = wid >> 2, nt = wid & 3, h = hp * 2 + hl, r = lane & 31, hh = lane >> 5;
        const bf16_t* Qs = (const bf16_t*)(lds + hl * HB); const bf16_t* Ks = Qs + 128 * 72; const bf16_t* VT = Ks + 128 * 72; const bf16_t* ST = VT + 64 * 136;
        bf16x8 qf[4];
#pragma unroll
        for (int ks = 0; ks < 4; ++ks) qf[ks] = *(const bf16x8*)(Qs + (nt * 32 + r) * 72 + ks * 16 + 8 * hh);
        f32x16 o0, o1;
#pragma unroll
        for (int i = 0; i < 16; ++i) { o0[i] = 0.f; o1[i] = 0.f; }
#pragma unroll
        for (int ks = 0; ks < 4; ++ks) { const bf16x8 a0 = *(const bf16x8*)(ST + r * 72 + ks * 16 + 8 * hh), a1 = *(const bf16x8*)(ST + (32 + r) * 72 + ks * 16 + 8 * hh);
            o0 = __builtin_amdgcn_mfma_f32_32x32x16_bf16(a0, qf[ks], o0, 0, 0, 0); o1 = __builtin_amdgcn_mfma_f32_32x32x16_bf16(a1, qf[ks], o1, 0, 0, 0); }
        for (int mt = 0; mt <= nt; ++mt) {
            f32x16 at;
#pragma unroll
            for (int i = 0; i < 16; ++i) at[i] = 0.f;
#pragma unroll
            for (int ks = 0; ks < 4; ++ks) { const bf16x8 a = *(const bf16x8*)(Ks + (mt * 32 + r) * 72 + ks * 16 + 8 * hh); at = __builtin_amdgcn_mfma_f32_32x32x16_bf16(a, qf[ks], at, 0, 0, 0); }
            if (mt == nt) {
#pragma unroll
                for (int i = 0; i < 16; ++i) { const int mrow = (i & 3) + 8 * (i >> 2) + 4 * hh; if (mrow > r) at[i] = 0.f; }
            }
#pragma unroll
            for (int s = 0; s < 2; ++s) {
                bf16x8 pb; u32x4 pw;
                pw.x = cvt_pk_bf16(at[8 * s + 0], at[8 * s + 1]); pw.y = cvt_pk_bf16(at[8 * s + 2], at[8 * s + 3]); pw.z = cvt_pk_bf16(at[8 * s + 4], at[8 * s + 5]); pw.w = cvt_pk_bf16(at[8 * s + 6], at[8 * s + 7]);
                pb = __builtin_bit_cast(bf16x8, pw);
                const int mb = mt * 32 + 16 * s + 4 * hh;
                u32x2 l0 = *(const u32x2*)(VT + r * 136 + mb), l1 = *(const u32x2*)(VT + r * 136 + mb + 8), h0 = *(const u32x2*)(VT + (32 + r) * 136 + mb), h1 = *(const u32x2*)(VT + (32 + r) * 136 + mb + 8);
                const bf16x8 a0 = __builtin_bit_cast(bf16x8, (u32x4){l0.x, l0.y, l1.x, l1.y}), a1 = __builtin_bit_cast(bf16x8, (u32x4){h0.x, h0.y, h1.x, h1.y});
                o0 = __builtin_amdgcn_mfma_f32_32x32x16_bf16(a0, pb, o0, 0, 0, 0); o1 = __builtin_amdgcn_mfma_f32_32x32x16_bf16(a1, pb, o1, 0, 0, 0);
            }
        }
        float s = 0.f;
#pragma unroll
        for (int i = 0; i < 16; ++i) s += o0[i] + o1[i];
        s += __shfl_xor(s, 32); const float mu = s * (1.0f / 64.0f);
        float q = 0.f;
#pragma unroll
        for (int i = 0; i < 16; ++i) { const float d0 = o0[i] - mu, d1 = o1[i] - mu; q += d0 * d0 + d1 * d1; }
        q += __shfl_xor(q, 32); const float rstd = rsqrtf(q * (1.0f / 64.0f) + 1e-5f);
        const int tok = c * 128 + nt * 32 + r;
        const bf16_t* GR = (const bf16_t*)(p.ws + WS_GR) + (size_t)tok * 512 + h * 64; bf16_t* mix = (bf16_t*)(p.ws + WS_MIX) + (size_t)tok * 1024 + 512 + h * 64;
#pragma unroll
        for (int t2 = 0; t2 < 2; ++t2)
#pragma unroll
            for (int gq = 0; gq < 4; ++gq) { const int dv = t2 * 32 + 8 * gq + 4 * hh; const u32x2 gw = *(const u32x2*)(GR + dv); const f32x4 gn = *(const f32x4*)(p.gn_g + h * 64 + dv);
                float y[4];
#pragma unroll
                for (int e = 0; e < 4; ++e) { const float ov = t2 ? o1[gq * 4 + e] : o0[gq * 4 + e]; const unsigned gb = (e < 2) ? gw.x : gw.y; const float g = __uint_as_float((e & 1) ? (gb & 0xffff0000u) : (gb << 16));
                    y[e] = (ov - mu) * rstd * gn[e] * (g / (1.0f + __expf(-g))); }
                u32x2 w; w.x = cvt_pk_bf16(y[0], y[1]); w.y = cvt_pk_bf16(y[2], y[3]); *(u32x2*)(mix + dv) = w; }
    }
    __syncthreads();
}


__device__ __forceinline__ float gelu_tanh(float x) { const float u = 0.7978845608028654f * (x + 0.044715f * x * x * x); const float e = __expf(2.0f * u); const float th = 1.0f - 2.0f / (e + 1.0f); return 0.5f * x * (1.0f + th); }

__device__ __forceinline__ void cmp_prompt_unit(const Params& p, unsigned char* lds, int kv, int n0) {
    int tid_op = threadIdx.x; asm volatile("" : "+v"(tid_op));
    const int tid = tid_op, wid = tid >> 6, lane = tid & 63, r = lane & 31, hh = lane >> 5;
    const bf16_t* KVC = (const bf16_t*)(p.ws + WS_KVC); const bf16_t* W1T = (const bf16_t*)(p.ws + WS_W1T) + (size_t)kv * 128 * 2048; const bf16_t* W2T = (const bf16_t*)(p.ws + WS_W2T) + (size_t)kv * 64 * 128;
    float* red = (float*)lds;
    bf16_t* hid = (bf16_t*)(lds + 32768);
    const int ht = wid & 3, kh = wid >> 2;
    const int n = n0 + (r >> 1), g = r & 1;
    const int nn = n < 1023 ? n : 1022;
    f32x16 acc;
#pragma unroll
    for (int i = 0; i < 16; ++i) acc[i] = 0.f;
    const bf16_t* ap = KVC + (size_t)(16 * nn + 16 * kh) * 256 + kv * 128 + g * 64 + 8 * hh;
    const bf16_t* bp = W1T + (size_t)(ht * 32 + r) * 2048 + (16 * kh) * 64 + 8 * hh;
    for (int l0 = 0; l0 < 16; l0 += 4) {
        bf16x8 af[4][4], bfr[4][4];
#pragma unroll
        for (int li = 0; li < 4; ++li)
#pragma unroll
            for (int ks = 0; ks < 4; ++ks) { af[li][ks] = *(const bf16x8*)(ap + (size_t)(l0 + li) * 256 + ks * 16); bfr[li][ks] = *(const bf16x8*)(bp + (l0 + li) * 64 + ks * 16); }
        __builtin_amdgcn_sched_barrier(0);
#pragma unroll
        for (int li = 0; li < 4; ++li)
#pragma unroll
            for (int ks = 0; ks < 4; ++ks) acc = __builtin_amdgcn_mfma_f32_32x32x16_bf16(af[li][ks], bfr[li][ks], acc, 0, 0, 0);
    }
#pragma unroll
    for (int i = 0; i < 16; ++i) { const int m = (i & 3) + 8 * (i >> 2) + 4 * hh; red[wid * 1024 + m * 32 + r] = acc[i]; }
    __syncthreads();
    const float* pet = (const float*)(p.ws + WS_PET) + kv * 1024;
    float ptsum = 0.f;
#pragma unroll
    for (int s8 = 0; s8 < 8; ++s8) ptsum += pet[s8 * 128 + (tid & 127)];
    for (int e = tid; e < 4096; e += 512) { const int m = e >> 7, hc = e & 127; const int t4 = hc >> 5, c = hc & 31;
        const float v = red[t4 * 1024 + m * 32 + c] + red[(4 + t4) * 1024 + m * 32 + c] + ptsum; hid[m * 136 + hc] = f2bf(gelu_tanh(v)); }
    __syncthreads();
    if (wid < 2) {
        f32x16 o;
#pragma unroll
        for (int i = 0; i < 16; ++i) o[i] = 0.f;
        bf16x8 w2f[8];
#pragma unroll
        for (int ks = 0; ks < 8; ++ks) w2f[ks] = *(const bf16x8*)(W2T + (size_t)(wid * 32 + r) * 128 + ks * 16 + 8 * hh);
#pragma unroll
        for (int ks = 0; ks < 8; ++ks) { const bf16x8 a = *(const bf16x8*)(hid + r * 136 + ks * 16 + 8 * hh); o = __builtin_amdgcn_mfma_f32_32x32x16_bf16(a, w2f[ks], o, 0, 0, 0); }
        bf16_t* dst = (bf16_t*)(p.ws + WS_KCMP) + (size_t)kv * 1024 * 128;
#pragma unroll
        for (int i = 0; i < 16; ++i) { const int m = (i & 3) + 8 * (i >> 2) + 4 * hh; const int nb = n0 + (m >> 1), gg = m & 1;
            dst[((size_t)nb * 2 + gg) * 64 + wid * 32 + r] = (nb < 1023) ? f2bf(o[i]) : (bf16_t)0; }
    }
    __syncthreads();
    if (kv == 0 && tid < 32) {
        const int nb = n0 + (tid >> 1), gg = tid & 1; const bf16_t* row = (const bf16_t*)(p.ws + WS_KCMP) + ((size_t)nb * 2 + gg) * 64; float ss = 0.f;
#pragma unroll
        for (int d8 = 0; d8 < 8; ++d8) { const bf16x8 v = *(const volatile bf16x8*)(row + d8 * 8);
#pragma unroll
            for (int e = 0; e < 8; ++e) { const float f = bf2f((bf16_t)v[e]); ss += f * f; } }
        atomicMax((unsigned*)(p.ws + WS_KCM) + gg, __float_as_uint(sqrtf(ss))); }
    __syncthreads();
}

__device__ __forceinline__ void vst_unit(const Params& p, unsigned char* lds, int s0) {
    int tid_op = threadIdx.x; asm volatile("" : "+v"(tid_op));
    const int tid = tid_op; bf16_t* t = (bf16_t*)lds;
    const bf16_t* KVS = (const bf16_t*)(p.ws + WS_KVS); bf16_t* VST = (bf16_t*)(p.ws + WS_VST);
    for (int i = tid; i < 64 * 16; i += 512) { const int s = i >> 4, c8 = i & 15; const bf16x8 v = *(const bf16x8*)(KVS + (size_t)(s0 + s) * 256 + 128 + c8 * 8);
#pragma unroll
        for (int e = 0; e < 8; ++e) t[(c8 * 8 + e) * 72 + s] = (bf16_t)v[e]; }
    __syncthreads();
    for (int i = tid; i < 128 * 8; i += 512) { const int c = i >> 3, s8 = i & 7; *(u32x4*)(VST + (size_t)c * SEQ + s0 + s8 * 8) = *(const u32x4*)(t + c * 72 + s8 * 8); }
    float* nrm = (float*)(lds + 32768);
    if (tid < 128) { const int key = tid & 63, gg = tid >> 6; float ss = 0.f;
#pragma unroll
        for (int d8 = 0; d8 < 8; ++d8) { const bf16x8 v = *(const bf16x8*)(KVS + (size_t)(s0 + key) * 256 + gg * 64 + d8 * 8);
#pragma unroll
            for (int e = 0; e < 8; ++e) { const float f = bf2f((bf16_t)v[e]); ss += f * f; } }
        nrm[tid] = sqrtf(ss); }
    __syncthreads();
    if (tid < 2) { float m = 0.f; for (int k = 0; k < 64; ++k) m = fmaxf(m, nrm[tid * 64 + k]); ((float*)(p.ws + WS_KBM))[tid * 256 + (s0 >> 6)] = m; }
    __syncthreads();
}

__device__ __forceinline__ void win_unit(const Params& p, unsigned char* lds, int g, int qt) {
    int tid_op = threadIdx.x; asm volatile("" : "+v"(tid_op));
    const int tid = tid_op, wid = tid >> 6, lane = tid & 63, r = lane & 31, hh = lane >> 5;
    bf16_t* Ks = (bf16_t*)lds;
    bf16_t* VT = Ks + 128 * 72;
    float* lut = (float*)(lds + 36864);
    const bf16_t* QA = (const bf16_t*)(p.ws + WS_QA); const bf16_t* KVW = (const bf16_t*)(p.ws + WS_KVW);
    const float* bl = (const float*)(p.ws + WS_BIAS);
    const int t0 = qt * 128, hr = wid & 3, head = g * 4 + hr, q0 = t0 + (wid >> 2) * 64;
    for (int i = tid; i < 4 * 768; i += 512) { const int hd = i / 768, d = (i % 768) - 127; lut[i] = (d < 0 || d > 512) ? -1e30f : bl[(g * 4 + hd) * 1032 + d]; }
    bf16x8 qf[2][4];
#pragma unroll
    for (int cb = 0; cb < 2; ++cb)
#pragma unroll
        for (int ks = 0; ks < 4; ++ks) qf[cb][ks] = *(const bf16x8*)(QA + (size_t)(q0 + cb * 32 + r) * 512 + head * 64 + ks * 16 + 8 * hh);
    f32x16 o[2][2]; float mrun[2], lrun[2];
#pragma unroll
    for (int cb = 0; cb < 2; ++cb) { mrun[cb] = -1e30f; lrun[cb] = 0.f;
#pragma unroll
        for (int dt = 0; dt < 2; ++dt)
#pragma unroll
            for (int i = 0; i < 16; ++i) o[cb][dt][i] = 0.f; }
    const float* mylut = lut + hr * 768 + 127;
    const int kstart = (t0 >= 512) ? t0 - 512 : 0;
    for (int kt = kstart; kt < t0 + 128; kt += 128) {
        __syncthreads();
        { const int key = tid >> 2, seg = tid & 3; const bf16_t* src = KVW + (size_t)(kt + key) * 256 + g * 64 + seg * 16;
          *(u32x4*)(Ks + key * 72 + seg * 16) = *(const u32x4*)src; *(u32x4*)(Ks + key * 72 + seg * 16 + 8) = *(const u32x4*)(src + 8); }
        { const int key = tid & 127, dq = tid >> 7; const bf16_t* src = KVW + (size_t)(kt + key) * 256 + 128 + g * 64 + dq * 16; const bf16x8 v0 = *(const bf16x8*)src, v1 = *(const bf16x8*)(src + 8);
#pragma unroll
          for (int e = 0; e < 8; ++e) { VT[(dq * 16 + e) * 136 + key] = (bf16_t)v0[e]; VT[(dq * 16 + 8 + e) * 136 + key] = (bf16_t)v1[e]; } }
        __syncthreads();
        for (int sub = 0; sub < 4; ++sub) {
            const int k0 = kt + sub * 32;
            if (k0 > q0 + 63 || k0 + 31 < q0 - 512) continue;
            bf16x8 kf[4];
#pragma unroll
            for (int ks = 0; ks < 4; ++ks) kf[ks] = *(const bf16x8*)(Ks + (sub * 32 + r) * 72 + ks * 16 + 8 * hh);
#pragma unroll
            for (int cb = 0; cb < 2; ++cb) {
                f32x16 sc;
#pragma unroll
                for (int i = 0; i < 16; ++i) sc[i] = 0.f;
#pragma unroll
                for (int ks = 0; ks < 4; ++ks) sc = __builtin_amdgcn_mfma_f32_32x32x16_bf16(kf[ks], qf[cb][ks], sc, 0, 0, 0);
                const int tq = q0 + cb * 32 + r; float mx = -1e30f;
#pragma unroll
                for (int i = 0; i < 16; ++i) { const int s = k0 + (i & 3) + 8 * (i >> 2) + 4 * hh; sc[i] += mylut[tq - s]; mx = fmaxf(mx, sc[i]); }
                mx = fmaxf(mx, __shfl_xor(mx, 32));
                const float mnew = fmaxf(mrun[cb], mx), alpha = __expf(mrun[cb] - mnew); mrun[cb] = mnew;
                float ps = 0.f;
#pragma unroll
                for (int i = 0; i < 16; ++i) { sc[i] = __expf(sc[i] - mnew); ps += sc[i]; }
                ps += __shfl_xor(ps, 32); lrun[cb] = lrun[cb] * alpha + ps;
#pragma unroll
                for (int dt = 0; dt < 2; ++dt)
#pragma unroll
                    for (int i = 0; i < 16; ++i) o[cb][dt][i] *= alpha;
#pragma unroll
                for (int s2 = 0; s2 < 2; ++s2) {
                    u32x4 pw; pw.x = cvt_pk_bf16(sc[8 * s2 + 0], sc[8 * s2 + 1]); pw.y = cvt_pk_bf16(sc[8 * s2 + 2], sc[8 * s2 + 3]); pw.z = cvt_pk_bf16(sc[8 * s2 + 4], sc[8 * s2 + 5]); pw.w = cvt_pk_bf16(sc[8 * s2 + 6], sc[8 * s2 + 7]);
                    const bf16x8 pb = __builtin_bit_cast(bf16x8, pw); const int mb = sub * 32 + 16 * s2 + 4 * hh;
#pragma unroll
                    for (int dt = 0; dt < 2; ++dt) { const u32x2 l0 = *(const u32x2*)(VT + (dt * 32 + r) * 136 + mb), l1 = *(const u32x2*)(VT + (dt * 32 + r) * 136 + mb + 8);
                        const bf16x8 a = __builtin_bit_cast(bf16x8, (u32x4){l0.x, l0.y, l1.x, l1.y});
                        o[cb][dt] = __builtin_amdgcn_mfma_f32_32x32x16_bf16(a, pb, o[cb][dt], 0, 0, 0); }
                }
            }
        }
    }
    float* OW = (float*)(p.ws + WS_OW); const float* gts = (const float*)(p.ws + WS_GATES);
#pragma unroll
    for (int cb = 0; cb < 2; ++cb) { const int tq = q0 + cb * 32 + r; const float sc = gts[(size_t)tq * 24 + 16 + head] / lrun[cb];
#pragma unroll
        for (int dt = 0; dt < 2; ++dt)
#pragma unroll
            for (int gq = 0; gq < 4; ++gq) { const int d = dt * 32 + 8 * gq + 4 * hh;
                *(f32x4*)(OW + (size_t)tq * 512 + head * 64 + d) = (f32x4){o[cb][dt][gq * 4 + 0] * sc, o[cb][dt][gq * 4 + 1] * sc, o[cb][dt][gq * 4 + 2] * sc, o[cb][dt][gq * 4 + 3] * sc}; } }
    __syncthreads();
}


__device__ __forceinline__ float dpp_quad_xor1(float x) { const int v = __builtin_bit_cast(int, x); return __builtin_bit_cast(float, __builtin_amdgcn_update_dpp(v, v, 0xB1, 0xf, 0xf, false)); }
__device__ __forceinline__ float dpp_quad_xor2(float x) { const int v = __builtin_bit_cast(int, x); return __builtin_bit_cast(float, __builtin_amdgcn_update_dpp(v, v, 0x4E, 0xf, 0xf, false)); }
__device__ __forceinline__ unsigned wave_max_u32(unsigned x) {
    unsigned y;
    y = (unsigned)__builtin_amdgcn_update_dpp((int)x, (int)x, 0x111, 0xf, 0xf, false); x = x > y ? x : y;
    y = (unsigned)__builtin_amdgcn_update_dpp((int)x, (int)x, 0x112, 0xf, 0xf, false); x = x > y ? x : y;
    y = (unsigned)__builtin_amdgcn_update_dpp((int)x, (int)x, 0x114, 0xf, 0xf, false); x = x > y ? x : y;
    y = (unsigned)__builtin_amdgcn_update_dpp((int)x, (int)x, 0x118, 0xf, 0xf, false); x = x > y ? x : y;
    const unsigned a = (unsigned)__builtin_amdgcn_readlane((int)x, 15), b = (unsigned)__builtin_amdgcn_readlane((int)x, 31), c = (unsigned)__builtin_amdgcn_readlane((int)x, 47), d = (unsigned)__builtin_amdgcn_readlane((int)x, 63);
    const unsigned ab = a > b ? a : b, cd = c > d ? c : d; return ab > cd ? ab : cd;
}
__device__ __forceinline__ void nsa_unit(const Params& p, unsigned char* lds, int g, int tt) {
    int tid_op = threadIdx.x; asm volatile("" : "+v"(tid_op));
    const int tid = tid_op, wid = tid >> 6, lane = tid & 63, r = lane & 31, hh = lane >> 5;
    float* imp = (float*)lds;
    bf16_t* Ks = (bf16_t*)(lds + 65536);
    bf16_t* VT = (bf16_t*)(lds + 65536 + 18432);
    float* lut = (float*)(lds + 131072);
    int* idxs = (int*)(lds + 147584) + wid * 128;
    unsigned long long* masks = (unsigned long long*)(lds + 151680);
    unsigned short* act = (unsigned short*)(lds + 153728);
    int* nact_p = (int*)(lds + 154240);
    const bf16_t* QA = (const bf16_t*)(p.ws + WS_QA); const bf16_t* KCMP = (const bf16_t*)(p.ws + WS_KCMP);
    const bf16_t* KVS = (const bf16_t*)(p.ws + WS_KVS); const bf16_t* VST = (const bf16_t*)(p.ws + WS_VST) + (size_t)g * 64 * SEQ;
    const float* bl = (const float*)(p.ws + WS_BIAS); const float* gts = (const float*)(p.ws + WS_GATES);
    const int t0 = tt * 64, tw0 = t0 + wid * 8;
    const int hr = r & 3, ti = r >> 2, tq = tw0 + ti, head = g * 4 + hr;
    for (int i = tid; i < 64 * 256; i += 512) imp[i] = 0.f;
    for (int i = tid; i < 4 * 1025; i += 512) { const int hd = i / 1025, n = i % 1025; lut[hd * 1032 + n] = bl[(g * 4 + hd) * 1032 + n]; }
    bf16x8 qf[4];
#pragma unroll
    for (int ks = 0; ks < 4; ++ks) qf[ks] = *(const bf16x8*)(QA + (size_t)tq * 512 + head * 64 + ks * 16 + 8 * hh);
    const int nkeys = (t0 + 63 >= 31) ? ((t0 + 63 - 31) >> 4) + 1 : 0;
    const float* mylut = lut + hr * 1032;
    float mshc;
    { float ss = 0.f;
#pragma unroll
      for (int ks = 0; ks < 4; ++ks)
#pragma unroll
          for (int e = 0; e < 8; ++e) { const float f = bf2f((bf16_t)qf[ks][e]); ss += f * f; }
      ss += __shfl_xor(ss, 32);
      const float kcm = __uint_as_float(((const unsigned*)(p.ws + WS_KCM))[g]);
      mshc = sqrtf(ss) * kcm * 1.0001f + 1e-3f; }
    __syncthreads();
    mshc += bl[(g * 4 + hr) * 1032 + 1025];
    const float bfar = mylut[1024] - mshc;
    float lrun = 0.f;
    for (int rep1 = 0; rep1 < (PROBE_DUP == 42 ? 2 : 1); ++rep1) { lrun = 0.f;
    for (int kt = 0; kt < nkeys; kt += 128) {
        __syncthreads();
        { const int key = tid >> 2, seg = tid & 3; const bf16_t* src = KCMP + ((size_t)(kt + key) * 2 + g) * 64 + seg * 16;
          *(u32x4*)(Ks + key * 72 + seg * 16) = *(const u32x4*)src; *(u32x4*)(Ks + key * 72 + seg * 16 + 8) = *(const u32x4*)(src + 8); }
        __syncthreads();
        for (int sub = 0; sub < 4; ++sub) {
            const int nb = kt + sub * 32; if (nb >= nkeys) break;
            f32x16 sc;
#pragma unroll
            for (int i = 0; i < 16; ++i) sc[i] = 0.f;
#pragma unroll
            for (int ks = 0; ks < 4; ++ks) { const bf16x8 kf = *(const bf16x8*)(Ks + (sub * 32 + r) * 72 + ks * 16 + 8 * hh); sc = __builtin_amdgcn_mfma_f32_32x32x16_bf16(kf, qf[ks], sc, 0, 0, 0); }
            float ps = 0.f;
            if (tw0 - (16 * (nb + 31) + 31) >= 1024) {
#pragma unroll
                for (int i = 0; i < 16; ++i) ps += __expf(fmaxf(sc[i] + bfar, -80.f));
            } else {
#pragma unroll
                for (int i = 0; i < 16; ++i) { const int n = nb + (i & 3) + 8 * (i >> 2) + 4 * hh; const int dc = tq - (16 * n + 31); const int di = dc < 0 ? 0 : (dc < 1024 ? dc : 1024);
                    const float pe = __expf(fmaxf(sc[i] + mylut[di] - mshc, -80.f)); ps += (dc >= 0) ? pe : 0.f; }
            }
            lrun += ps;
        }
    }
    }
    lrun += __shfl_xor(lrun, 32);
    const float inv_l = (tq >= 31) ? 1.0f / lrun : 0.f;
    f32x16 oc0, oc1;
#pragma unroll
    for (int i = 0; i < 16; ++i) { oc0[i] = 0.f; oc1[i] = 0.f; }
    float carry = 0.f;
    for (int kt = 0; kt < nkeys; kt += 128) {
        __syncthreads();
        { const int key = tid >> 2, seg = tid & 3; const bf16_t* src = KCMP + ((size_t)(kt + key) * 2 + g) * 64 + seg * 16;
          *(u32x4*)(Ks + key * 72 + seg * 16) = *(const u32x4*)src; *(u32x4*)(Ks + key * 72 + seg * 16 + 8) = *(const u32x4*)(src + 8); }
        { const int key = tid & 127, dq = tid >> 7; const bf16_t* src = KCMP + (size_t)1024 * 128 + ((size_t)(kt + key) * 2 + g) * 64 + dq * 16; const bf16x8 v0 = *(const bf16x8*)src, v1 = *(const bf16x8*)(src + 8);
#pragma unroll
          for (int e = 0; e < 8; ++e) { VT[(dq * 16 + e) * 136 + key] = (bf16_t)v0[e]; VT[(dq * 16 + 8 + e) * 136 + key] = (bf16_t)v1[e]; } }
        __syncthreads();
        for (int sub = 0; sub < 4; ++sub) {
            const int nb = kt + sub * 32; if (nb >= nkeys) break;
            f32x16 sc;
#pragma unroll
            for (int i = 0; i < 16; ++i) sc[i] = 0.f;
#pragma unroll
            for (int ks = 0; ks < 4; ++ks) { const bf16x8 kf = *(const bf16x8*)(Ks + (sub * 32 + r) * 72 + ks * 16 + 8 * hh); sc = __builtin_amdgcn_mfma_f32_32x32x16_bf16(kf, qf[ks], sc, 0, 0, 0); }
            if (tw0 - (16 * (nb + 31) + 31) >= 1024) {
#pragma unroll
                for (int i = 0; i < 16; ++i) sc[i] = __expf(fmaxf(sc[i] + bfar, -80.f)) * inv_l;
            } else {
#pragma unroll
                for (int i = 0; i < 16; ++i) { const int n = nb + (i & 3) + 8 * (i >> 2) + 4 * hh; const int dc = tq - (16 * n + 31); const int di = dc < 0 ? 0 : (dc < 1024 ? dc : 1024);
                    const float pe = __expf(fmaxf(sc[i] + mylut[di] - mshc, -80.f)) * inv_l; sc[i] = (dc >= 0) ? pe : 0.f; }
            }
#pragma unroll
            for (int s2 = 0; s2 < 2; ++s2) {
                u32x4 pw; pw.x = cvt_pk_bf16(sc[8 * s2 + 0], sc[8 * s2 + 1]); pw.y = cvt_pk_bf16(sc[8 * s2 + 2], sc[8 * s2 + 3]); pw.z = cvt_pk_bf16(sc[8 * s2 + 4], sc[8 * s2 + 5]); pw.w = cvt_pk_bf16(sc[8 * s2 + 6], sc[8 * s2 + 7]);
                const bf16x8 pb = __builtin_bit_cast(bf16x8, pw); const int mb = sub * 32 + 16 * s2 + 4 * hh;
                { const u32x2 l0 = *(const u32x2*)(VT + r * 136 + mb), l1 = *(const u32x2*)(VT + r * 136 + mb + 8); const bf16x8 a = __builtin_bit_cast(bf16x8, (u32x4){l0.x, l0.y, l1.x, l1.y}); oc0 = __builtin_amdgcn_mfma_f32_32x32x16_bf16(a, pb, oc0, 0, 0, 0); }
                { const u32x2 l0 = *(const u32x2*)(VT + (32 + r) * 136 + mb), l1 = *(const u32x2*)(VT + (32 + r) * 136 + mb + 8); const bf16x8 a = __builtin_bit_cast(bf16x8, (u32x4){l0.x, l0.y, l1.x, l1.y}); oc1 = __builtin_amdgcn_mfma_f32_32x32x16_bf16(a, pb, oc1, 0, 0, 0); }
            }
            float gs[4], ls[4], px[4];
#pragma unroll
            for (int q = 0; q < 4; ++q) { gs[q] = (sc[4 * q] + sc[4 * q + 1]) + (sc[4 * q + 2] + sc[4 * q + 3]); ls[q] = sc[4 * q + 3];
                gs[q] += dpp_quad_xor1(gs[q]); gs[q] += dpp_quad_xor2(gs[q]); ls[q] += dpp_quad_xor1(ls[q]); ls[q] += dpp_quad_xor2(ls[q]); px[q] = __shfl_xor(ls[q], 32); }
            if (hr == 0) {
#pragma unroll
                for (int q = 0; q < 4; ++q) { const float prev = hh ? px[q] : (q > 0 ? px[q > 0 ? q - 1 : 0] : carry); const int j = (nb >> 2) + 2 * q + hh;
                    imp[(wid * 8 + ti) * 256 + j] = gs[q] + prev; }
            }
            carry = px[3];
        }
    }
    {
        const int nsub = (nkeys + 31) >> 5, jn = nsub * 8;
        if (hr == 0 && hh == 0 && jn < 256 && nkeys > 0) imp[(wid * 8 + ti) * 256 + jn] = carry;
    }
    {
        float* ocb = (float*)(p.ws + WS_OC) + (size_t)tq * 512 + head * 64; const float gc = gts[(size_t)tq * 24 + head];
#pragma unroll
        for (int i = 0; i < 16; ++i) { const int d = (i & 3) + 8 * (i >> 2) + 4 * hh; ocb[d] = gc * oc0[i]; ocb[32 + d] = gc * oc1[i]; }
    }
    __builtin_amdgcn_wave_barrier(); asm volatile("s_waitcnt lgkmcnt(0)" ::: "memory");
    for (int rep2 = 0; rep2 < (PROBE_DUP == 43 ? 2 : 1); ++rep2)
    for (int i = 0; i < 8; ++i) {
        const int tk = tw0 + i, cur = tk >> 6; unsigned key[4];
#pragma unroll
        for (int k = 0; k < 4; ++k) { const int j = lane + 64 * k; const bool forced = (j == 0) || (j == cur) || (j == cur - 1);
            const float scv = forced ? 1e4f : imp[(wid * 8 + i) * 256 + j];
            key[k] = (j <= cur) ? __float_as_uint(scv) + 1u : 0u; }
        for (int sel = 0; sel < 16; ++sel) {
            unsigned best = key[0] > key[1] ? key[0] : key[1]; const unsigned b2 = key[2] > key[3] ? key[2] : key[3]; best = best > b2 ? best : b2;
            best = wave_max_u32(best);
            int jsel = -1;
            if (best != 0u) {
                const unsigned long long m0 = __ballot(key[0] == best), m1 = __ballot(key[1] == best), m2 = __ballot(key[2] == best), m3 = __ballot(key[3] == best);
                if (m0) jsel = __ffsll((long long)m0) - 1; else if (m1) jsel = 64 + __ffsll((long long)m1) - 1; else if (m2) jsel = 128 + __ffsll((long long)m2) - 1; else jsel = 192 + __ffsll((long long)m3) - 1;
                const int kl = jsel >> 6, ll = jsel & 63;
#pragma unroll
                for (int k = 0; k < 4; ++k) if (k == kl && lane == ll) key[k] = 0u;
            }
            if (lane == 0) idxs[i * 16 + sel] = jsel;
        }
    }
    __builtin_amdgcn_wave_barrier(); asm volatile("s_waitcnt lgkmcnt(0)" ::: "memory");
    float* Mst = (float*)(lds + 155392);
    const int c16 = lane & 15, quad = lane >> 4;
    f32x4 osA[4], osB[4]; float laccA = 0.f, laccB = 0.f;
    for (int rep3 = 0; rep3 < (PROBE_DUP == 44 ? 2 : 1); ++rep3) {
    {
        const float* kbm = (const float*)(p.ws + WS_KBM) + g * 256;
        for (int i = 0; i < 8; ++i) { const int tk = tw0 + i;
            const int jj = (lane < 16) ? idxs[i * 16 + lane] : -1; float km = (jj >= 0) ? kbm[jj] : 0.f;
#pragma unroll
            for (int o = 8; o >= 1; o >>= 1) km = fmaxf(km, __shfl_xor(km, o));
            km = __shfl(km, 0);
            const bf16_t* qp = QA + tk * 512 + g * 256 + lane * 4; const u32x2 qw = *(const u32x2*)qp;
            const float q0 = __uint_as_float(qw.x << 16), q1 = __uint_as_float(qw.x & 0xffff0000u), q2 = __uint_as_float(qw.y << 16), q3 = __uint_as_float(qw.y & 0xffff0000u);
            float ss = q0 * q0 + q1 * q1 + q2 * q2 + q3 * q3;
#pragma unroll
            for (int o = 8; o >= 1; o >>= 1) ss += __shfl_xor(ss, o);
            if ((lane & 15) == 0) Mst[(wid * 8 + i) * 4 + (lane >> 4)] = sqrtf(ss) * km * 1.0001f + 1e-3f; }
    }
    __syncthreads();
    for (int i = tid; i < 256; i += 512) masks[i] = 0ull;
    if (tid < 256) { float bm = -1e30f; const int hd = tid >> 6; for (int n = tid & 63; n <= 1024; n += 64) bm = fmaxf(bm, lut[hd * 1032 + n]);
#pragma unroll
        for (int o = 32; o >= 1; o >>= 1) bm = fmaxf(bm, __shfl_xor(bm, o));
        if ((tid & 63) == 0) ((float*)(lds + 154240 + 64))[hd] = bm; }
    __syncthreads();
    { const int* ia = (const int*)(lds + 147584); const float* bmh = (const float*)(lds + 154240 + 64);
      for (int e = tid; e < 1024; e += 512) { const int j = ia[e]; if (j >= 0) atomicOr(&masks[j], 1ull << (e >> 4)); }
      if (tid < 256) Mst[tid] += bmh[tid & 3]; }
    __syncthreads();
    if (wid == 0) { int run = 0;
        for (int base = 0; base < 256; base += 64) { const int j = base + lane; const bool nz = masks[j] != 0ull; const unsigned long long bal = __ballot(nz);
            const int pos = run + __popcll(bal & ((1ull << lane) - 1ull)); if (nz) act[pos] = (unsigned short)j; run += __popcll(bal); }
        if (lane == 0) *nact_p = run; }
    __syncthreads();
    {
        const int nact = *nact_p;
        const int slot = c16 >> 2, hsl = c16 & 3, swz = c16 & 7;
        const float* slut = lut + hsl * 1032;
        bf16x8 qA[2], qB[2];
        { const int qo = (g * 4 + hsl) * 64 + quad * 8;
          qA[0] = *(const bf16x8*)(QA + (tw0 + slot) * 512 + qo); qA[1] = *(const bf16x8*)(QA + (tw0 + slot) * 512 + qo + 32);
          qB[0] = *(const bf16x8*)(QA + (tw0 + 4 + slot) * 512 + qo); qB[1] = *(const bf16x8*)(QA + (tw0 + 4 + slot) * 512 + qo + 32); }
        const float mshA = Mst[(wid * 8 + slot) * 4 + hsl], mshB = Mst[(wid * 8 + 4 + slot) * 4 + hsl];
        laccA = 0.f; laccB = 0.f;
#pragma unroll
        for (int dt = 0; dt < 4; ++dt) { osA[dt] = (f32x4){0.f, 0.f, 0.f, 0.f}; osB[dt] = (f32x4){0.f, 0.f, 0.f, 0.f}; }
        const int drow = tid >> 3, dseg = (tid & 7) ^ (drow & 7);
#define SEL_DMA(set, pi) do { _Pragma("unroll") for (int _b = 0; _b < 2; ++_b) { const int _a = 2 * (pi) + _b; const int _j = act[_a < nact ? _a : nact - 1]; \
            LAS unsigned char* _k = (LAS unsigned char*)lds + ((set) * 2 + _b) * 16384 + __builtin_amdgcn_readfirstlane(wid) * 1024; \
            __builtin_amdgcn_global_load_lds((const unsigned*)(KVS + (64 * _j + drow) * 256 + g * 64 + dseg * 8), (LAS unsigned*)_k, 16, 0, 0); \
            __builtin_amdgcn_global_load_lds((const unsigned*)(VST + drow * SEQ + 64 * _j + dseg * 8), (LAS unsigned*)(_k + 8192), 16, 0, 0); } } while (0)
#define SEL_VISIT(QF, MSH, LACC, OS, TB, NIB) do { \
            const bool cval = ((NIB) >> slot) & 1; const int tkl = (TB) + slot; \
            bf16x8 kf[4][2]; u32x2 vv[2][4][2]; \
            _Pragma("unroll") for (int mt = 0; mt < 4; ++mt) { const unsigned char* kr = Kb + (mt * 16 + c16) * 128; kf[mt][0] = *(const bf16x8*)(kr + ((quad ^ swz) * 16)); kf[mt][1] = *(const bf16x8*)(kr + (((4 + quad) ^ swz) * 16)); } \
            __builtin_amdgcn_sched_barrier(0); \
            f32x4 sv[4]; \
            _Pragma("unroll") for (int mt = 0; mt < 4; ++mt) { sv[mt] = __builtin_amdgcn_mfma_f32_16x16x32_bf16(kf[mt][0], QF[0], (f32x4){0.f, 0.f, 0.f, 0.f}, 0, 0, 0); \
                sv[mt] = __builtin_amdgcn_mfma_f32_16x16x32_bf16(kf[mt][1], QF[1], sv[mt], 0, 0, 0); } \
            __builtin_amdgcn_sched_barrier(0); \
            _Pragma("unroll") for (int kk = 0; kk < 2; ++kk) _Pragma("unroll") for (int dt = 0; dt < 4; ++dt) { const unsigned char* vr = Vb + (dt * 16 + c16) * 128; \
                vv[kk][dt][0] = *(const u32x2*)(vr + (((4 * kk + (quad >> 1)) ^ swz) * 16) + 8 * (quad & 1)); vv[kk][dt][1] = *(const u32x2*)(vr + (((4 * kk + 2 + (quad >> 1)) ^ swz) * 16) + 8 * (quad & 1)); } \
            __builtin_amdgcn_sched_barrier(0); \
            float ps = 0.f; \
            if ((TB) - 64 * j - 63 >= 1024) { const float bc = slut[1024] - (MSH); \
                _Pragma("unroll") for (int mt = 0; mt < 4; ++mt) _Pragma("unroll") for (int e = 0; e < 4; ++e) { const float pe = __expf(fmaxf(sv[mt][e] + bc, -80.f)); sv[mt][e] = cval ? pe : 0.f; ps += sv[mt][e]; } \
            } else { const int dbase = tkl - 64 * j - 4 * quad; \
                _Pragma("unroll") for (int mt = 0; mt < 4; ++mt) { float bb[4]; \
                    _Pragma("unroll") for (int e = 0; e < 4; ++e) { int ds = dbase - mt * 16 - e; ds = ds < 0 ? 0 : (ds > 1024 ? 1024 : ds); bb[e] = slut[ds]; } \
                    _Pragma("unroll") for (int e = 0; e < 4; ++e) { const int ds = dbase - mt * 16 - e; const float pe = __expf(fmaxf(sv[mt][e] + bb[e] - (MSH), -80.f)); sv[mt][e] = (cval && ds >= 0) ? pe : 0.f; ps += sv[mt][e]; } } } \
            LACC += ps; \
            _Pragma("unroll") for (int kk = 0; kk < 2; ++kk) { \
                u32x4 pw; pw.x = cvt_pk_bf16(sv[2 * kk][0], sv[2 * kk][1]); pw.y = cvt_pk_bf16(sv[2 * kk][2], sv[2 * kk][3]); pw.z = cvt_pk_bf16(sv[2 * kk + 1][0], sv[2 * kk + 1][1]); pw.w = cvt_pk_bf16(sv[2 * kk + 1][2], sv[2 * kk + 1][3]); \
                const bf16x8 pa = __builtin_bit_cast(bf16x8, pw); \
                _Pragma("unroll") for (int dt = 0; dt < 4; ++dt) { const u32x2 l0 = vv[kk][dt][0], l1 = vv[kk][dt][1]; const bf16x8 vb = __builtin_bit_cast(bf16x8, (u32x4){l0.x, l0.y, l1.x, l1.y}); \
                    OS[dt] = __builtin_amdgcn_mfma_f32_16x16x32_bf16(pa, vb, OS[dt], 0, 0, 0); } } \
        } while (0)
        const int npair = (nact + 1) >> 1;
        SEL_DMA(0, 0); if (npair > 1) SEL_DMA(1, 1); if (npair > 2) SEL_DMA(2, 2); if (npair > 3) SEL_DMA(3, 3);
        for (int it = 0; it < npair; it += 2) {
            { const int younger = (it == 0) ? npair - 2 : 0; if (younger >= 2) asm volatile("s_waitcnt vmcnt(8)" ::: "memory"); else if (younger == 1) asm volatile("s_waitcnt vmcnt(4)" ::: "memory"); else asm volatile("s_waitcnt vmcnt(0)" ::: "memory"); }
            asm volatile("" ::: "memory"); __builtin_amdgcn_s_barrier(); asm volatile("" ::: "memory");
            if (it >= 2) { if (it + 2 < npair) SEL_DMA((it + 2) & 3, it + 2); if (it + 3 < npair) SEL_DMA((it + 3) & 3, it + 3); }
            for (int b = 0; b < 4; ++b) {
                const int a = 2 * it + b; if (a >= nact) break;
                const int j = act[a]; const unsigned long long mk = masks[j];
                const unsigned nib8 = (unsigned)__builtin_amdgcn_readfirstlane((int)(unsigned)(mk >> (wid * 8))) & 0xffu;
                if (nib8 == 0u) continue;
                const unsigned char* Kb = lds + ((((it + (b >> 1)) & 3) * 2) + (b & 1)) * 16384; const unsigned char* Vb = Kb + 8192;
                if (nib8 & 0xfu) SEL_VISIT(qA, mshA, laccA, osA, tw0, nib8 & 0xfu);
                if (nib8 >> 4) SEL_VISIT(qB, mshB, laccB, osB, tw0 + 4, nib8 >> 4);
            }
        }
#undef SEL_DMA
#undef SEL_VISIT
    }
    }
    __syncthreads();
    {
        float* fin = imp + wid * 8 * 256;
        laccA += __shfl_xor(laccA, 16); laccA += __shfl_xor(laccA, 32); laccB += __shfl_xor(laccB, 16); laccB += __shfl_xor(laccB, 32);
        float wA[4], wB[4];
#pragma unroll
        for (int hq = 0; hq < 4; ++hq) { const float la = __shfl(laccA, quad * 4 + hq), lb = __shfl(laccB, quad * 4 + hq);
            wA[hq] = gts[(size_t)(tw0 + quad) * 24 + 8 + g * 4 + hq] / la; wB[hq] = gts[(size_t)(tw0 + 4 + quad) * 24 + 8 + g * 4 + hq] / lb; }
#pragma unroll
        for (int dt = 0; dt < 4; ++dt)
#pragma unroll
            for (int hq = 0; hq < 4; ++hq) { fin[quad * 256 + hq * 64 + dt * 16 + c16] = wA[hq] * osA[dt][hq]; fin[(4 + quad) * 256 + hq * 64 + dt * 16 + c16] = wB[hq] * osB[dt][hq]; }
    }
    float* oc = imp + wid * 8 * 256;
    __builtin_amdgcn_wave_barrier(); asm volatile("s_waitcnt lgkmcnt(0)" ::: "memory");
    {
        const float* OW = (const float*)(p.ws + WS_OW); bf16_t* mix = (bf16_t*)(p.ws + WS_MIX);
        const float* OCb = (const float*)(p.ws + WS_OC);
        for (int i = 0; i < 8; ++i) { const int tk = tw0 + i; const f32x4 a = *(const f32x4*)(oc + i * 256 + lane * 4), b = *(const f32x4*)(OW + (size_t)tk * 512 + g * 256 + lane * 4) + *(const f32x4*)(OCb + (size_t)tk * 512 + g * 256 + lane * 4);
            u32x2 w; w.x = cvt_pk_bf16(a[0] + b[0], a[1] + b[1]); w.y = cvt_pk_bf16(a[2] + b[2], a[3] + b[3]); *(u32x2*)(mix + (size_t)tk * 1024 + g * 256 + lane * 4) = w; }
    }
    __syncthreads();
}


template <int K0, int K1> __device__ __forceinline__ void cmp_sample_issue(const Params& p, int u, f32x4 (&v)[33]) {
    int tid = threadIdx.x; asm volatile("" : "+v"(tid)); const int b = u >> 6, kv = (u >> 5) & 1, grp = u & 31; const int p0 = grp * 512;
    const int* pt = p.page_tab + b * 128 + (p0 >> 7);
    int pg[5];
#pragma unroll
    for (int i = 0; i < 5; ++i) pg[i] = pt[(p0 >> 7) + i < 128 ? i : 0];
#pragma unroll
    for (int k = K0; k < K1; ++k) { const int idx = k * 512 + tid, q = idx >> 5, f4 = idx & 31, pos = p0 + q; const int pi = q >> 7;
        const int page = pi == 0 ? pg[0] : (pi == 1 ? pg[1] : (pi == 2 ? pg[2] : (pi == 3 ? pg[3] : pg[4])));
        if (pos < PAST) v[k] = __builtin_nontemporal_load((const f32x4*)(p.cache_c + (((size_t)page * 128 + (pos & 127)) * 2 + kv) * 128 + f4 * 4));
        else v[k] = (f32x4){0.f, 0.f, 0.f, 0.f}; }
}
constexpr int CS_NPF = 26;
__device__ __forceinline__ void cmp_sample_stream(const Params& p, unsigned char* lds) {
    int tid_op = threadIdx.x; asm volatile("" : "+v"(tid_op));
    const int tid = tid_op, wid = tid >> 6, lane = tid & 63, r = lane & 31, hh = lane >> 5, G = gridDim.x;
    bf16_t* X = (bf16_t*)lds;
    int u = blockIdx.x; if (u >= 2048) return;
    f32x4 v[33];
    cmp_sample_issue<0, CS_NPF>(p, u, v);
    for (;;) {
        const int b = u >> 6, kv = (u >> 5) & 1, grp = u & 31; const int un = u + G; const bool more = un < 2048;
        const bf16_t* W1T = (const bf16_t*)(p.ws + WS_W1T) + (size_t)kv * 128 * 2048; const bf16_t* W2T = (const bf16_t*)(p.ws + WS_W2T) + (size_t)kv * 64 * 128;
        cmp_sample_issue<CS_NPF, 33>(p, u, v);
        { int tid_o = tid; asm volatile("" : "+v"(tid_o));
#pragma unroll
          for (int k = 0; k < 33; ++k) { const int idx = k * 512 + tid_o, q = idx >> 5, f4 = idx & 31;
            u32x2 w; w.x = cvt_pk_bf16(v[k][0], v[k][1]); w.y = cvt_pk_bf16(v[k][2], v[k][3]); *(u32x2*)(X + ((q & 15) * 33 + (q >> 4)) * 136 + f4 * 4) = w; } }
        const float* pet = (const float*)(p.ws + WS_PET) + kv * 1024; float ptsum = 0.f;
#pragma unroll
        for (int s8 = 0; s8 < 8; ++s8) ptsum += pet[s8 * 128 + (tid & 127)];
        const int rt2 = wid & 1, et = (wid >> 1) & 1;
        bf16_t* W2s = (bf16_t*)(lds + 143616);
        { const u32x4 wa = *(const u32x4*)(W2T + tid * 16), wb = *(const u32x4*)(W2T + tid * 16 + 8); *(u32x4*)(W2s + tid * 16) = wa; *(u32x4*)(W2s + tid * 16 + 8) = wb; }
        __syncthreads();
        const int ct = wid & 3, kh = wid >> 2; const int nl0 = (r >> 1), g = r & 1;
        f32x16 acc0, acc1;
#pragma unroll
        for (int i = 0; i < 16; ++i) { acc0[i] = 0.f; acc1[i] = 0.f; }
        const bf16_t* bp = W1T + (size_t)(ct * 32 + r) * 2048 + (16 * kh) * 64 + 8 * hh;
#define CS_BATCH(L0, NL, ISSUE) do { bf16x8 bf[NL][4]; \
            _Pragma("unroll") for (int li = 0; li < NL; ++li) _Pragma("unroll") for (int ks = 0; ks < 4; ++ks) bf[li][ks] = *(const bf16x8*)(bp + ((L0) + li) * 64 + ks * 16); \
            if ((ISSUE) && more) cmp_sample_issue<0, CS_NPF>(p, un, v); \
            __builtin_amdgcn_sched_barrier(0); \
            _Pragma("unroll") for (int li = 0; li < NL; ++li) { const int l = 16 * kh + (L0) + li; const bf16_t* ap = X + ((l & 15) * 33 + nl0 + (l >> 4)) * 136 + g * 64 + 8 * hh; \
                _Pragma("unroll") for (int ks = 0; ks < 4; ++ks) { const bf16x8 a0 = *(const bf16x8*)(ap + ks * 16), a1 = *(const bf16x8*)(ap + 16 * 136 + ks * 16); \
                    acc0 = __builtin_amdgcn_mfma_f32_32x32x16_bf16(a0, bf[li][ks], acc0, 0, 0, 0); acc1 = __builtin_amdgcn_mfma_f32_32x32x16_bf16(a1, bf[li][ks], acc1, 0, 0, 0); } } \
            __builtin_amdgcn_sched_barrier(0); } while (0)
        if (PROBE_DUP == 35) { CS_BATCH(0, 4, false); CS_BATCH(4, 4, false); CS_BATCH(8, 4, false); CS_BATCH(12, 2, false); CS_BATCH(14, 2, false);
#pragma unroll
            for (int i = 0; i < 16; ++i) { acc0[i] = 0.f; acc1[i] = 0.f; } }
        CS_BATCH(0, 4, false); CS_BATCH(4, 4, false); CS_BATCH(8, 4, false); CS_BATCH(12, 2, false); CS_BATCH(14, 2, true);
#undef CS_BATCH
        for (int rep5 = 0; rep5 < (PROBE_DUP == 36 ? 2 : 1); ++rep5) {
        __syncthreads();
        float* red = (float*)lds;
#pragma unroll
        for (int i = 0; i < 16; ++i) { const int m = (i & 3) + 8 * (i >> 2) + 4 * hh; red[(((kh * 2 + 0) * 4 + ct) * 32 + m) * 32 + r] = acc0[i]; red[(((kh * 2 + 1) * 4 + ct) * 32 + m) * 32 + r] = acc1[i]; }
        __syncthreads();
        bf16_t* hid = (bf16_t*)(lds + 65536);
        for (int e = tid; e < 64 * 128; e += 512) { const int m = e >> 7, hc = e & 127; const int rt = m >> 5, mm = m & 31, c4 = hc >> 5, cc = hc & 31;
            const float vv = red[(((0 * 2 + rt) * 4 + c4) * 32 + mm) * 32 + cc] + red[(((1 * 2 + rt) * 4 + c4) * 32 + mm) * 32 + cc] + ptsum;
            hid[m * 136 + hc] = f2bf(gelu_tanh(vv)); }
        __syncthreads();
        if (wid < 4) {
            f32x16 o;
#pragma unroll
            for (int i = 0; i < 16; ++i) o[i] = 0.f;
#pragma unroll
            for (int ks = 0; ks < 8; ++ks) { const bf16x8 a = *(const bf16x8*)(hid + (rt2 * 32 + r) * 136 + ks * 16 + 8 * hh), wb = *(const bf16x8*)(W2s + (et * 32 + r) * 128 + ks * 16 + 8 * hh); o = __builtin_amdgcn_mfma_f32_32x32x16_bf16(a, wb, o, 0, 0, 0); }
            bf16_t* dst = (bf16_t*)(p.ws + WS_KCMPS) + ((size_t)b * 2 + kv) * 1024 * 128;
#pragma unroll
            for (int i = 0; i < 16; ++i) { const int m = rt2 * 32 + (i & 3) + 8 * (i >> 2) + 4 * hh; const int n = grp * 32 + (m >> 1), gg = m & 1;
                dst[((size_t)n * 2 + gg) * 64 + et * 32 + r] = (n < 1023) ? f2bf(o[i]) : (bf16_t)0; }
        }
        __syncthreads();
        }
        if (!more) break;
        u = un;
    }
}

__device__ __forceinline__ void softmax4(float* sc, int pitch, int nk) {
    const int tid = threadIdx.x, wid = tid >> 6, lane = tid & 63;
    if (wid < 4) { float* s = sc + wid * pitch; float mx = -1e30f;
        for (int k = lane; k < nk; k += 64) mx = fmaxf(mx, s[k]);
#pragma unroll
        for (int o = 32; o >= 1; o >>= 1) mx = fmaxf(mx, __shfl_xor(mx, o));
        float sum = 0.f;
        for (int k = lane; k < nk; k += 64) { const float e = __expf(s[k] - mx); s[k] = e; sum += e; }
        sum = wave_sum(sum); const float inv = 1.0f / sum;
        for (int k = lane; k < nk; k += 64) s[k] *= inv; }
}

__device__ __forceinline__ void nsa_sample_unit(const Params& p, unsigned char* lds, int b, int g) {
    int tid_op = threadIdx.x; asm volatile("" : "+v"(tid_op));
    const int tid = tid_op, wid = tid >> 6, lane = tid & 63;
    constexpr int PITCH = 1040;
    float* qv = (float*)lds;
    float* sc = qv + 256;
    float* osum = sc + 4 * PITCH;
    float* part = osum + 256;
    float* impv = part + 2048;
    int* sidx = (int*)(impv + 264);
    const float** kptr = (const float**)(lds + 32768);
    const float* zs = (const float*)(p.ws + WS_ZS) + (size_t)b * NZ; const float* bl = (const float*)(p.ws + WS_BIAS); const float* gts_dummy = nullptr; (void)gts_dummy;
    const int* pt = p.page_tab + b * 128;
    if (tid < 256) { qv[tid] = zs[ZC_QA + g * 256 + tid] * 0.125f; osum[tid] = 0.f; }
    __syncthreads();
    const int ph = tid >> 6 & 3, pd = tid & 63;
    const float gate_c = sigmoidf_(zs[ZC_GT + 0 + g * 4 + ph]), gate_s = sigmoidf_(zs[ZC_GT + 8 + g * 4 + ph]), gate_w = sigmoidf_(zs[ZC_GT + 16 + g * 4 + ph]);
    {
        const bf16_t* KC = (const bf16_t*)(p.ws + WS_KCMPS) + ((size_t)b * 2) * 1024 * 128; const bf16_t* VC = KC + (size_t)1024 * 128;
        for (int n = tid; n < 1023; n += 512) { const bf16_t* kr = KC + ((size_t)n * 2 + g) * 64; float a0 = 0.f, a1 = 0.f, a2 = 0.f, a3 = 0.f;
#pragma unroll 1
            for (int d8 = 0; d8 < 8; ++d8) { const bf16x8 kk = *(const bf16x8*)(kr + d8 * 8);
#pragma unroll
                for (int e = 0; e < 8; ++e) { const float kf = bf2f((bf16_t)kk[e]); const int d = d8 * 8 + e; a0 += qv[d] * kf; a1 += qv[64 + d] * kf; a2 += qv[128 + d] * kf; a3 += qv[192 + d] * kf; } }
            const int dc = PAST - (16 * n + 31); const int bi = dc < 1024 ? dc : 1024;
            sc[n] = a0 + bl[(g * 4 + 0) * 1032 + bi]; sc[PITCH + n] = a1 + bl[(g * 4 + 1) * 1032 + bi]; sc[2 * PITCH + n] = a2 + bl[(g * 4 + 2) * 1032 + bi]; sc[3 * PITCH + n] = a3 + bl[(g * 4 + 3) * 1032 + bi]; }
        __syncthreads();
        softmax4(sc, PITCH, 1023);
        __syncthreads();
        { float o0 = 0.f, o1 = 0.f, o2 = 0.f, o3 = 0.f;
          for (int k = wid; k < 1023; k += 64) { float v[8];
#pragma unroll
              for (int u = 0; u < 8; ++u) { const int kk = k + 8 * u; v[u] = (kk < 1023) ? bf2f(VC[((size_t)kk * 2 + g) * 64 + pd]) : 0.f; }
#pragma unroll
              for (int u = 0; u < 8; ++u) { const int kk = k + 8 * u; if (kk < 1023) { o0 += sc[kk] * v[u]; o1 += sc[PITCH + kk] * v[u]; o2 += sc[2 * PITCH + kk] * v[u]; o3 += sc[3 * PITCH + kk] * v[u]; } } }
          part[wid * 256 + pd] = o0; part[wid * 256 + 64 + pd] = o1; part[wid * 256 + 128 + pd] = o2; part[wid * 256 + 192 + pd] = o3; }
        for (int j = tid; j < 257; j += 512) { float sacc = 0.f;
            for (int n = 4 * j - 1; n <= 4 * j + 3; ++n) if (n >= 0 && n < 1023) sacc += sc[n] + sc[PITCH + n] + sc[2 * PITCH + n] + sc[3 * PITCH + n];
            impv[j] = sacc; }
        __syncthreads();
        if (tid < 256) { float a = 0.f;
#pragma unroll
            for (int w = 0; w < 8; ++w) a += part[w * 256 + tid];
            osum[tid] += gate_c * a; }
        if (wid == 0) { unsigned long long key[5];
#pragma unroll
            for (int k = 0; k < 5; ++k) { const int j = lane + 64 * k; const bool forced = (j == 0) || (j == 256) || (j == 255); const float v = (j < 257) ? (forced ? 1e4f : impv[j]) : 0.f;
                key[k] = (j < 257) ? (((unsigned long long)__float_as_uint(v) << 32) | (unsigned long long)(512 - j)) : 0ull; }
            for (int sel = 0; sel < 16; ++sel) { unsigned long long best = key[0];
#pragma unroll
                for (int k = 1; k < 5; ++k) best = best > key[k] ? best : key[k];
#pragma unroll
                for (int o = 32; o >= 1; o >>= 1) { const unsigned long long ot = __shfl_xor(best, o); best = best > ot ? best : ot; }
                if (lane == 0) sidx[sel] = 512 - (int)(best & 0x3ffull);
#pragma unroll
                for (int k = 0; k < 5; ++k) if (key[k] == best) key[k] = 0ull; } }
        __syncthreads();
    }
    for (int br = 0; br < 2; ++br) {
        int nk;
        if (br == 0) { nk = 1024;
            for (int k = tid; k < 1024; k += 512) { const int j = sidx[k >> 6], pos = 64 * j + (k & 63); const float* rp = nullptr;
                if (pos < PAST) rp = p.cache_s + (((size_t)pt[pos >> 7] * 128 + (pos & 127)) * 2) * 128 + g * 64; else if (pos == PAST) rp = zs + ZC_KVS + g * 64;
                kptr[k] = rp; ((int*)(lds + 32768 + 8192))[k] = PAST - pos; }
        } else { nk = 513;
            for (int k = tid; k < 513; k += 512) { kptr[k] = (k < 512) ? p.st_win + (((size_t)b * 512 + k) * 2) * 128 + g * 64 : zs + ZC_KVW + g * 64; ((int*)(lds + 32768 + 8192))[k] = 512 - k; } }
        __syncthreads();
        const int* dist = (const int*)(lds + 32768 + 8192);
        for (int k = tid; k < nk; k += 512) { const float* kr = kptr[k]; const int ds = dist[k];
            if (kr == nullptr || ds < 0) { sc[k] = -1e30f; sc[PITCH + k] = -1e30f; sc[2 * PITCH + k] = -1e30f; sc[3 * PITCH + k] = -1e30f; continue; }
            float a0 = 0.f, a1 = 0.f, a2 = 0.f, a3 = 0.f;
#pragma unroll 2
            for (int d4 = 0; d4 < 16; ++d4) { const f32x4 kk = *(const f32x4*)(kr + d4 * 4);
#pragma unroll
                for (int e = 0; e < 4; ++e) { const int d = d4 * 4 + e; a0 += qv[d] * kk[e]; a1 += qv[64 + d] * kk[e]; a2 += qv[128 + d] * kk[e]; a3 += qv[192 + d] * kk[e]; } }
            const int bi = ds < 1024 ? ds : 1024;
            sc[k] = a0 + bl[(g * 4 + 0) * 1032 + bi]; sc[PITCH + k] = a1 + bl[(g * 4 + 1) * 1032 + bi]; sc[2 * PITCH + k] = a2 + bl[(g * 4 + 2) * 1032 + bi]; sc[3 * PITCH + k] = a3 + bl[(g * 4 + 3) * 1032 + bi]; }
        __syncthreads();
        softmax4(sc, PITCH, nk);
        __syncthreads();
        { float o0 = 0.f, o1 = 0.f, o2 = 0.f, o3 = 0.f;
          for (int k = wid; k < nk; k += 64) { float v[8];
#pragma unroll
              for (int u = 0; u < 8; ++u) { const int kk = k + 8 * u; const float* kr = (kk < nk) ? kptr[kk] : nullptr; v[u] = (kr != nullptr) ? kr[128 + pd] : 0.f; }
#pragma unroll
              for (int u = 0; u < 8; ++u) { const int kk = k + 8 * u; if (kk < nk) { o0 += sc[kk] * v[u]; o1 += sc[PITCH + kk] * v[u]; o2 += sc[2 * PITCH + kk] * v[u]; o3 += sc[3 * PITCH + kk] * v[u]; } } }
          part[wid * 256 + pd] = o0; part[wid * 256 + 64 + pd] = o1; part[wid * 256 + 128 + pd] = o2; part[wid * 256 + 192 + pd] = o3; }
        __syncthreads();
        if (tid < 256) { float a = 0.f;
#pragma unroll
            for (int w = 0; w < 8; ++w) a += part[w * 256 + tid];
            osum[tid] += (br == 0 ? gate_s : gate_w) * a; }
        __syncthreads();
    }
    if (tid < 256) ((bf16_t*)(p.ws + WS_MIX))[(size_t)(SEQ + b) * 1024 + g * 256 + tid] = f2bf(osum[tid]);
    __syncthreads();
}

__device__ __forceinline__ void phase3(const Params& p, unsigned char* lds) {
    const int G = gridDim.x, bid = blockIdx.x;
    for (int rep = 0; rep < (PROBE_DUP == 31 ? 2 : 1); ++rep) for (int u = bid; u < 256; u += G) win_unit(p, lds, u & 1, u >> 1);
    for (int rep = 0; rep < (PROBE_DUP == 32 ? 2 : 1); ++rep) for (int u = bid; u < 1024; u += G) ret_uc_unit(p, lds, u >> 3, u & 7);
    for (int rep = 0; rep < (PROBE_DUP == 30 ? 2 : 1); ++rep) cmp_sample_stream(p, lds);
    for (int rep = 0; rep < (PROBE_DUP == 33 ? 2 : 1); ++rep) { for (int u = bid; u < 128; u += G) cmp_prompt_unit(p, lds, u & 1, (u >> 1) * 16);
    for (int u = G - 1 - bid; u < 256; u += G) vst_unit(p, lds, u * 64); }
}
__device__ __forceinline__ void phase4(const Params& p, unsigned char* lds) {
    const int G = gridDim.x, bid = blockIdx.x, tid = threadIdx.x, wid = tid >> 6, lane = tid & 63;
    for (int rep = 0; rep < (PROBE_DUP == 41 ? 2 : 1); ++rep) for (int u = bid; u < 512; u += G) nsa_unit(p, lds, u & 1, 255 - (u >> 1));
    for (int rep = 0; rep < (PROBE_DUP == 40 ? 2 : 1); ++rep) for (int u = G - 1 - bid; u < 64; u += G) nsa_sample_unit(p, lds, u >> 1, u & 1);
    for (int u = bid; u < 16; u += G) ret_scan(p, u * 512 + tid);
    for (int u = (G - 1 - bid) * 8 + wid; u < NB * 8; u += G * 8) ret_sample_wave(p, u >> 3, u & 7, lane);
}
__device__ __forceinline__ void phase5(const Params& p, unsigned char* lds) {
    const int G = gridDim.x, bid = blockIdx.x;
    for (int u = bid; u < 512; u += G) ret_out_unit(p, lds, u >> 2, u & 3);
}

struct EpiRes {
    static constexpr bool PERM = false, AFTER_DRAIN = false;
    const float* base; float* dst; const float* gate;
    __device__ __forceinline__ void operator()(const f32x4 (&acc)[2][2][4][2], const pg8::Unit& u, int wr, int wc, int fr, int fq) const {
        const int row0 = u.pm * 256 + wr * 64 + fr; const int cb = u.pn * 256 + wc * 32 + 4 * fq;
        f32x4 gv[2][2];
#pragma unroll
        for (int bj = 0; bj < 2; ++bj)
#pragma unroll
            for (int n = 0; n < 2; ++n) gv[bj][n] = *(const f32x4*)(gate + cb + bj * 128 + n * 16);
#pragma unroll
        for (int ai = 0; ai < 2; ++ai)
#pragma unroll
            for (int m = 0; m < 4; ++m) { const size_t ro = (size_t)(row0 + ai * 128 + m * 16) * 1024;
#pragma unroll
                for (int bj = 0; bj < 2; ++bj)
#pragma unroll
                    for (int n = 0; n < 2; ++n) { const int c = cb + bj * 128 + n * 16; const f32x4 b = *(const f32x4*)(base + ro + c);
                        *(f32x4*)(dst + ro + c) = b + gv[bj][n] * acc[ai][bj][m][n]; } }
    }
};
__device__ __forceinline__ void phase6(const Params& p, unsigned char* lds) {
    const int G = gridDim.x, bid = blockIdx.x;
    const bf16_t* MIX = (const bf16_t*)(p.ws + WS_MIX); const bf16_t* WoutT = (const bf16_t*)(p.ws + WS_WOUT_T);
    float* X1 = (float*)(p.ws + WS_X1); const float* mod = (const float*)(p.ws + WS_MOD);
    {
        pg8::Gemm g{MIX, WoutT, SEQ, 1024, 1024}; pg8::StaticOrder S; S.init(SEQ, 1024, G, bid);
        EpiRes E{p.x_p, X1, mod + 2048};
        pg8::gemm_phase<EpiRes, pg8::StaticOrder, true, true>((LAS unsigned char*)lds, g, S, E);
    }
    __syncthreads();
    for (int u = bid; u < 32; u += G)
        skinny32_unit(lds, MIX + (size_t)SEQ * 1024, WoutT, 1024, u * 32, [&](int m, int n, float v) {
            X1[(size_t)(SEQ + m) * 1024 + n] = p.x_s[(size_t)m * 1024 + n] + mod[(size_t)(1 + m) * 6144 + 2048 + n] * v; });
}
__device__ __forceinline__ void phase7(const Params& p, unsigned char* lds) {
    const int tid = threadIdx.x, wid = tid >> 6, lane = tid & 63, G = gridDim.x, bid = blockIdx.x;
    float* sA = (float*)lds; float* sB = sA + 1024;
    const float* X1 = (const float*)(p.ws + WS_X1); bf16_t* HN2 = (bf16_t*)(p.ws + WS_HN2); const float* mod = (const float*)(p.ws + WS_MOD);
    int cur = -1;
    for (int u = bid; u < 256 + NB; u += G) {
        const int mr = (u < 256) ? 0 : (1 + u - 256);
        if (mr != cur) { __syncthreads(); for (int c = tid; c < 1024; c += 512) { sA[c] = p.g_ffn[c] * (1.0f + mod[(size_t)mr * 6144 + 4096 + c]); sB[c] = mod[(size_t)mr * 6144 + 3072 + c]; } __syncthreads(); cur = mr; }
        if (u < 256) { for (int i = 0; i < 8; ++i) { const int row = u * 64 + wid * 8 + i; norm_row_store(X1 + (size_t)row * 1024, sA, sB, HN2 + (size_t)row * 1024, lane); } }
        else if (wid == 0) { const int row = SEQ + u - 256; norm_row_store(X1 + (size_t)row * 1024, sA, sB, HN2 + (size_t)row * 1024, lane); }
    }
}
struct EpiUp {
    static constexpr bool PERM = false, AFTER_DRAIN = false;
    unsigned char* ws; float* out;
    __device__ __forceinline__ void operator()(const f32x4 (&acc)[2][2][4][2], const pg8::Unit& u, int wr, int wc, int fr, int fq) const {
        const int pn = u.pn; const int row0 = u.pm * 256 + wr * 64 + fr; const int cb = wc * 32 + 4 * fq;
        bf16_t* bdst = (pn < 11) ? (bf16_t*)(ws + WS_AG) + pn * 256 : (bf16_t*)(ws + WS_AV) + (pn - 11) * 256;
#pragma unroll
        for (int ai = 0; ai < 2; ++ai)
#pragma unroll
            for (int m = 0; m < 4; ++m) { const int row = row0 + ai * 128 + m * 16;
#pragma unroll
                for (int bj = 0; bj < 2; ++bj)
#pragma unroll
                    for (int n = 0; n < 2; ++n) { const int c = cb + bj * 128 + n * 16; const f32x4 v = acc[ai][bj][m][n];
                        u32x2 w; w.x = cvt_pk_bf16(v[0], v[1]); w.y = cvt_pk_bf16(v[2], v[3]);
                        *(u32x2*)(bdst + (size_t)row * DFF + c) = w;
                        if (pn < 11 && row >= SEQ - 2) *(f32x4*)(out + O_CONV_P + (size_t)(row - (SEQ - 2)) * DFF + pn * 256 + c) = v; } }
    }
};
__device__ __forceinline__ void phase8(const Params& p, unsigned char* lds) {
    const int G = gridDim.x, bid = blockIdx.x;
    const bf16_t* HN2 = (const bf16_t*)(p.ws + WS_HN2); const bf16_t* WupT = (const bf16_t*)(p.ws + WS_WUP_T);
    {
        pg8::Gemm g{HN2, WupT, SEQ, 5632, 1024}; pg8::StaticOrder S; S.init(SEQ, 5632, G, bid);
        EpiUp E{p.ws, p.out};
        pg8::gemm_phase<EpiUp, pg8::StaticOrder, true, true>((LAS unsigned char*)lds, g, S, E);
    }
    __syncthreads();
    float* ags = (float*)(p.ws + WS_AGS); float* avs = (float*)(p.ws + WS_AVS); float* out = p.out;
    for (int u = G - 1 - bid; u < 176; u += G)
        skinny32_unit(lds, HN2 + (size_t)SEQ * 1024, WupT, 1024, u * 32, [&](int m, int n, float v) {
            if (n < DFF) { ags[(size_t)m * DFF + n] = v; out[O_CONV_S + ((size_t)m * 2 + 1) * DFF + n] = v; } else avs[(size_t)m * DFF + (n - DFF)] = v; });
    { int nr; const int rk = idle_rank((SEQ / 256) * (5632 / 256), G, bid, nr); if (rk >= 0) tr_stream(p, lds, 2, rk, nr); }
}
__device__ __forceinline__ void phase9(const Params& p, unsigned char* lds) {
    const int G = gridDim.x, bid = blockIdx.x, tid = threadIdx.x;
    const bf16_t* AG = (const bf16_t*)(p.ws + WS_AG); const bf16_t* AV = (const bf16_t*)(p.ws + WS_AV); bf16_t* H = (bf16_t*)(p.ws + WS_H);
    const int gt = bid * 512 + tid, GT = G * 512;
    for (int it = gt; it < 512 * 352; it += GT) {
        const int rb = it / 352, cg = it % 352; const int c0 = cg * 8, t0 = rb * 32;
        float w0[8], w1[8], w2[8], cb[8], p2[8], p1[8];
#pragma unroll
        for (int e = 0; e < 8; ++e) { w0[e] = p.conv_w[c0 + e]; w1[e] = p.conv_w[DFF + c0 + e]; w2[e] = p.conv_w[2 * DFF + c0 + e]; cb[e] = p.conv_b[c0 + e]; p2[e] = 0.f; p1[e] = 0.f; }
        if (t0 > 0) { const bf16x8 a = *(const bf16x8*)(AG + (size_t)(t0 - 2) * DFF + c0), b = *(const bf16x8*)(AG + (size_t)(t0 - 1) * DFF + c0);
#pragma unroll
            for (int e = 0; e < 8; ++e) { p2[e] = bf2f((bf16_t)a[e]); p1[e] = bf2f((bf16_t)b[e]); } }
        for (int tb = t0; tb < t0 + 32; tb += 8) {
            bf16x8 av8[8], vv8[8];
#pragma unroll
            for (int r8 = 0; r8 < 8; ++r8) { av8[r8] = *(const bf16x8*)(AG + (size_t)(tb + r8) * DFF + c0); vv8[r8] = *(const bf16x8*)(AV + (size_t)(tb + r8) * DFF + c0); }
            __builtin_amdgcn_sched_barrier(0);
#pragma unroll
            for (int r8 = 0; r8 < 8; ++r8) { float y[8];
#pragma unroll
                for (int e = 0; e < 8; ++e) { const float ag = bf2f((bf16_t)av8[r8][e]); const float cv = cb[e] + w0[e] * p2[e] + w1[e] * p1[e] + w2[e] * ag; y[e] = cv / (1.0f + __expf(-cv)) * bf2f((bf16_t)vv8[r8][e]); p2[e] = p1[e]; p1[e] = ag; }
                u32x4 w; w.x = cvt_pk_bf16(y[0], y[1]); w.y = cvt_pk_bf16(y[2], y[3]); w.z = cvt_pk_bf16(y[4], y[5]); w.w = cvt_pk_bf16(y[6], y[7]);
                *(u32x4*)(H + (size_t)(tb + r8) * DFF + c0) = w; }
        }
    }
    const float* ags = (const float*)(p.ws + WS_AGS); const float* avs = (const float*)(p.ws + WS_AVS); bf16_t* HS = (bf16_t*)(p.ws + WS_HS);
    for (int i = gt; i < NB * DFF; i += GT) { const int b = i / DFF, c = i % DFF;
        const float cv = p.conv_b[c] + p.conv_w[c] * p.st_conv[(size_t)b * 2 * DFF + c] + p.conv_w[DFF + c] * p.st_conv[(size_t)b * 2 * DFF + DFF + c] + p.conv_w[2 * DFF + c] * ags[i];
        HS[i] = f2bf(cv / (1.0f + __expf(-cv)) * avs[i]); }
}
__device__ __forceinline__ void phase10(const Params& p, unsigned char* lds) {
    const int G = gridDim.x, bid = blockIdx.x;
    const bf16_t* H = (const bf16_t*)(p.ws + WS_H); const bf16_t* WdnT = (const bf16_t*)(p.ws + WS_WDN_T);
    float* X1 = (float*)(p.ws + WS_X1); const float* mod = (const float*)(p.ws + WS_MOD);
    {
        pg8::Gemm g{H, WdnT, SEQ, 1024, DFF}; pg8::StaticOrder S; S.init(SEQ, 1024, G, bid);
        EpiRes E{X1, X1, mod + 5120};
        pg8::gemm_phase<EpiRes, pg8::StaticOrder, true, true>((LAS unsigned char*)lds, g, S, E);
    }
    __syncthreads();
    const bf16_t* HS = (const bf16_t*)(p.ws + WS_HS);
    for (int u = bid; u < 32; u += G)
        skinny32_unit(lds, HS, WdnT, DFF, u * 32, [&](int m, int n, float v) {
            float* x = X1 + (size_t)(SEQ + m) * 1024 + n; *x = *x + mod[(size_t)(1 + m) * 6144 + 5120 + n] * v; });
}
__device__ __forceinline__ void phase11(const Params& p, unsigned char* lds) {
    const int tid = threadIdx.x, wid = tid >> 6, lane = tid & 63, G = gridDim.x, bid = blockIdx.x;
    const float* X1 = (const float*)(p.ws + WS_X1);
    for (int r = bid * 8 + wid; r < SEQ + NB; r += G * 8) {
        const float* xr = X1 + (size_t)r * 1024; float* dst = (r < SEQ) ? p.out + O_YP + (size_t)r * 1024 : p.out + O_YS + (size_t)(r - SEQ) * 1024;
        f32x4 v[4]; float ss = 0.f;
#pragma unroll
        for (int j = 0; j < 4; ++j) { v[j] = *(const f32x4*)(xr + lane * 4 + 256 * j); ss += v[j][0] * v[j][0] + v[j][1] * v[j][1] + v[j][2] * v[j][2] + v[j][3] * v[j][3]; }
        ss = wave_sum(ss); const float rstd = rsqrtf(ss * (1.0f / 1024.0f) + 1e-6f);
#pragma unroll
        for (int j = 0; j < 4; ++j) { const int c = lane * 4 + 256 * j; const f32x4 g = *(const f32x4*)(p.g_fin + c); *(f32x4*)(dst + c) = v[j] * rstd * g; }
    }
}

constexpr int LDS_BYTES = 163840, LDS_CTL = LDS_BYTES - 64;
constexpr int N_PHASES = 12;
__global__ void __launch_bounds__(512, 2) fwd_kernel(Params p) {
    extern __shared__ __attribute__((aligned(16))) unsigned char lds[];
    const int lo = (int)p.ph_lo, hi = (int)p.ph_hi;
    if (threadIdx.x < 16) ((LAS unsigned*)((LAS unsigned char*)lds + LDS_CTL))[threadIdx.x] = 0u;
    __syncthreads();
    XcdBarrier bar; bar.bar = (unsigned*)(p.ws + WS_BAR); bar.x = 0; bar.st = nullptr;
    if (hi - lo > 1) bar = xcd_barrier_post((unsigned*)(p.ws + WS_BAR), (volatile LAS unsigned*)((LAS unsigned char*)lds + LDS_CTL));
#define IN(k) (lo <= (k) && (k) < hi)
#define SEAM(k) do { if (IN(k) && IN((k) + 1)) xcd_barrier(bar); } while (0)
    if (IN(0)) { phase0(p, lds); if (PROBE_DUP == 0) { xcd_barrier(bar); phase0(p, lds); } } SEAM(0);
    if (IN(1)) { phase1(p, lds); if (PROBE_DUP == 1) { xcd_barrier(bar); phase1(p, lds); } } SEAM(1);
    if (IN(2)) { phase2(p, lds); if (PROBE_DUP == 2) { xcd_barrier(bar); phase2(p, lds); } } SEAM(2);
    if (IN(3)) { phase3(p, lds); if (PROBE_DUP == 3) { xcd_barrier(bar); phase3(p, lds); } } SEAM(3);
    if (IN(4)) { phase4(p, lds); if (PROBE_DUP == 4) { xcd_barrier(bar); phase4(p, lds); } } SEAM(4);
    if (IN(5)) { phase5(p, lds); if (PROBE_DUP == 5) { xcd_barrier(bar); phase5(p, lds); } } SEAM(5);
    if (IN(6)) { phase6(p, lds); if (PROBE_DUP == 6) { xcd_barrier(bar); phase6(p, lds); } } SEAM(6);
    if (IN(7)) { phase7(p, lds); if (PROBE_DUP == 7) { xcd_barrier(bar); phase7(p, lds); } } SEAM(7);
    if (IN(8)) { phase8(p, lds); if (PROBE_DUP == 8) { xcd_barrier(bar); phase8(p, lds); } } SEAM(8);
    if (IN(9)) { phase9(p, lds); if (PROBE_DUP == 9) { xcd_barrier(bar); phase9(p, lds); } } SEAM(9);
    if (IN(10)) { phase10(p, lds); if (PROBE_DUP == 10) { xcd_barrier(bar); phase10(p, lds); } } SEAM(10);
    if (IN(11)) { phase11(p, lds); if (PROBE_DUP == 11) { xcd_barrier(bar); phase11(p, lds); } }
#undef IN
#undef SEAM
}

extern "C" void kernel_launch(void* const* d_in, const int* in_sizes, int n_in, void* d_out, int out_size, void* d_ws, size_t ws_size, hipStream_t stream) {
    static int grid = 0;
    if (grid == 0) {
        if (n_in != 29 || out_size != (int)O_END || ws_size < WS_END) { fprintf(stderr, "kernel_launch: unexpected sizes n_in %d out %d ws %zu (need %zu)\n", n_in, out_size, ws_size, (size_t)WS_END); grid = -1; return; }
        int dev = 0, cus = 0;
        if (hipGetDevice(&dev) != hipSuccess || hipDeviceGetAttribute(&cus, hipDeviceAttributeMultiprocessorCount, dev) != hipSuccess) { grid = -1; return; }
        if (hipFuncSetAttribute((const void*)fwd_kernel, hipFuncAttributeMaxDynamicSharedMemorySize, LDS_BYTES) != hipSuccess) { fprintf(stderr, "kernel_launch: hipFuncSetAttribute failed\n"); grid = -1; return; }
        int per_cu = 0;
        if (hipOccupancyMaxActiveBlocksPerMultiprocessor(&per_cu, (const void*)fwd_kernel, 512, LDS_BYTES) != hipSuccess || per_cu < 1) fprintf(stderr, "kernel_launch: occupancy query says %d\n", per_cu);
        (void)hipGetLastError();
        grid = cus;
    }
    if (grid < 0) return;
    (void)hipMemsetAsync((char*)d_ws + WS_BAR, 0, 16384, stream);
    Params p{};
    p.x_p = (const float*)d_in[0]; p.x_s = (const float*)d_in[1]; p.cache_c = (const float*)d_in[2]; p.cache_s = (const float*)d_in[3]; p.st_win = (const float*)d_in[4];
    p.st_ret = (const float*)d_in[5]; p.st_conv = (const float*)d_in[6]; p.page_tab = (const int*)d_in[7]; p.c_p = (const float*)d_in[8]; p.c_s = (const float*)d_in[9];
    p.w_ada = (const float*)d_in[10]; p.b_ada = (const float*)d_in[11]; p.g_mix = (const float*)d_in[12]; p.w_in = (const float*)d_in[13]; p.pe_k = (const float*)d_in[14]; p.pe_v = (const float*)d_in[15];
    p.w1_k = (const float*)d_in[16]; p.w1_v = (const float*)d_in[17]; p.w2_k = (const float*)d_in[18]; p.w2_v = (const float*)d_in[19]; p.table = (const float*)d_in[20]; p.gn_g = (const float*)d_in[21];
    p.w_out = (const float*)d_in[22]; p.g_ffn = (const float*)d_in[23]; p.w_up = (const float*)d_in[24]; p.conv_w = (const float*)d_in[25]; p.conv_b = (const float*)d_in[26]; p.w_down = (const float*)d_in[27]; p.g_fin = (const float*)d_in[28];
    p.out = (float*)d_out; p.ws = (unsigned char*)d_ws;
#if MK_ONE_LAUNCH
    p.ph_lo = 0; p.ph_hi = N_PHASES;
    hipLaunchKernelGGL(fwd_kernel, dim3(grid), dim3(512), LDS_BYTES, stream, p);
#else
    for (int ph = 0; ph < N_PHASES; ++ph) { if (DBG_SKIP_MIX && ph == 5) continue; p.ph_lo = ph; p.ph_hi = ph + 1; hipLaunchKernelGGL(fwd_kernel, dim3(grid), dim3(512), LDS_BYTES, stream, p); }
#endif
}
```

Baseline: 1.669 ms.

## Fuse causal conv and SiLU gate into up-proj GEMM epilogue, batch top-k selection

The up-projection GEMM now uses overlapping M tiles (248 output rows per 256-row tile, with 2 halo rows per 64-row group) and interleaved gate/value weight columns. The causal depthwise conv, SiLU and gating then run in the GEMM epilogue using cross-lane shuffles, so the separate conv pass and the round trip of AG/AV through global memory are removed. The top-k block selection now handles four query rows at once and skips the forced blocks. The selected-block loop is driven by a precompiled list of active visits instead of per-block mask checks. In exchange, the GEMM does about 3% redundant work from the overlapping tiles, uses more registers in the epilogue, and the selection and indexing logic becomes more complex.

Measured after the change: 1.556 ms. 1.07x faster.

```diff
diff --git a/kernel.hip b/kernel.hip
--- a/kernel.hip
+++ b/kernel.hip
@@ -171,17 +171,18 @@
     __device__ __forceinline__ void a_ready(const Unit&) const {}
     __device__ __forceinline__ void done(const Unit&) const {}
 };
-template <class Epi, class Sched, bool ALIGN_EPI = false, bool SP2 = false>
+template <class Epi, class Sched, bool ALIGN_EPI = false, bool SP2 = false, int AG = 64>
 __device__ __forceinline__ void gemm_phase(LAS unsigned char* lds, const Gemm g, const Sched& S, const Epi& E) {
     const int tid = threadIdx.x, wid = __builtin_amdgcn_readfirstlane(tid >> 6), lane = tid & 63, wr = wid >> 2, wc = wid & 3, fr = lane & 15, fq = lane >> 4;
     const int K = g.K, nt = K / BK;
     unsigned voffA[2], voffB[2];
 #pragma unroll
     for (int i = 0; i < 2; ++i) { int R, C; stage_rc(tid * 16 + i * 8192, R, C); const int Rb = Epi::PERM ? ((R & ~31) + perm32(R & 31)) : R;
-        voffA[i] = (unsigned)(R * K + C) * 2u; voffB[i] = (unsigned)(Rb * K + C) * 2u; }
+        voffA[i] = (unsigned)(((R >> 6) * AG + (R & 63)) * K + C) * 2u; voffB[i] = (unsigned)(Rb * K + C) * 2u; }
     const size_t kstep = (size_t)(BK * 2);
     const size_t hstep = (size_t)HALF * K * 2;
     const size_t tstep = 2 * hstep;
+    const size_t hstepA = (size_t)2 * AG * K * 2, tstepA = 2 * hstepA;
     const unsigned ldsw = (unsigned)wid * 1024u;
     const int aoff = lds_byte(wr * 64 + fr, fq * 8), boff = lds_byte(wc * 32 + fr, fq * 8);
 #define PG8_SA(b, h) (((b) * 2 + (h)) * HTB)
@@ -208,16 +209,16 @@
 #pragma unroll
                 for (int n = 0; n < 2; ++n) acc[a][b][m][n] = (f32x4){0.f, 0.f, 0.f, 0.f};
     bf16x8 At[4][2], B0[2][2], B1[2][2];
-    const char* cA = (const char*)g.A + (size_t)cur.pm * tstep; const char* cB = (const char*)g.Bt + (size_t)cur.pn * tstep;
+    const char* cA = (const char*)g.A + (size_t)cur.pm * tstepA; const char* cB = (const char*)g.Bt + (size_t)cur.pn * tstep;
     S.a_ready(cur);
     if constexpr (SP2) {
-        PG8_STAGE(PG8_SB(0, 0), cB, voffB); PG8_STAGE(PG8_SB(0, 1), cB + hstep, voffB); PG8_STAGE(PG8_SA(0, 0), cA, voffA); PG8_STAGE(PG8_SA(0, 1), cA + hstep, voffA);
+        PG8_STAGE(PG8_SB(0, 0), cB, voffB); PG8_STAGE(PG8_SB(0, 1), cB + hstep, voffB); PG8_STAGE(PG8_SA(0, 0), cA, voffA); PG8_STAGE(PG8_SA(0, 1), cA + hstepA, voffA);
         if (wr == 1) PG8_BAR;
         PG8_WAIT_V(2); PG8_BAR;
         PG8_STAGE(PG8_SB(1, 0), cB + kstep, voffB); PG8_STAGE(PG8_SA(1, 0), cA + kstep, voffA); PG8_STAGE(PG8_SB(1, 1), cB + hstep + kstep, voffB);
         PG8_WAIT_V(6); PG8_BAR;
     } else {
-        PG8_STAGE(PG8_SB(0, 0), cB, voffB); PG8_STAGE(PG8_SA(0, 0), cA, voffA); PG8_STAGE(PG8_SB(0, 1), cB + hstep, voffB); PG8_STAGE(PG8_SA(0, 1), cA + hstep, voffA);
+        PG8_STAGE(PG8_SB(0, 0), cB, voffB); PG8_STAGE(PG8_SA(0, 0), cA, voffA); PG8_STAGE(PG8_SB(0, 1), cB + hstep, voffB); PG8_STAGE(PG8_SA(0, 1), cA + hstepA, voffA);
         if (wr == 1) PG8_BAR;
         PG8_WAIT_V(4); PG8_BAR;
         PG8_STAGE(PG8_SB(1, 0), cB + kstep, voffB); PG8_STAGE(PG8_SA(1, 0), cA + kstep, voffA); PG8_STAGE(PG8_SB(1, 1), cB + hstep + kstep, voffB);
@@ -225,7 +226,7 @@
     }
     for (;;) {
         const bool has_next = S.next(ui + 1, nxt);
-        const char* nA = has_next ? (const char*)g.A + (size_t)nxt.pm * tstep : cA; const char* nB = has_next ? (const char*)g.Bt + (size_t)nxt.pn * tstep : cB;
+        const char* nA = has_next ? (const char*)g.A + (size_t)nxt.pm * tstepA : cA; const char* nB = has_next ? (const char*)g.Bt + (size_t)nxt.pn * tstep : cB;
         for (int t = 0; t < nt; t += 2) {
             const bool last = (t == nt - 2);
             const char* a1 = cA + (size_t)(t + 1) * kstep;
@@ -233,16 +234,16 @@
             const char* a3 = a2 + kstep; const char* b3 = b2 + kstep;
             if (last && has_next) S.a_ready(nxt);
             if constexpr (SP2) {
-            PG8_LDB(B0, 0, 0); PG8_LDB(B1, 0, 1); PG8_SCHED; PG8_LDA(At, 0, 0); PG8_STAGE(PG8_SA(1, 1), a1 + hstep, voffA);
+            PG8_LDB(B0, 0, 0); PG8_LDB(B1, 0, 1); PG8_SCHED; PG8_LDA(At, 0, 0); PG8_STAGE(PG8_SA(1, 1), a1 + hstepA, voffA);
             PG8_WAIT_V(8); PG8_WAIT_L(0); PG8_BAR; PG8_MMA(0, 0, At, B0); PG8_MMA(0, 1, At, B1); PG8_BAR; PG8_SCHED;
             PG8_LDA(At, 0, 1); PG8_STAGE(PG8_SB(0, 0), b2, voffB); PG8_STAGE(PG8_SB(0, 1), b2 + hstep, voffB); PG8_STAGE(PG8_SA(0, 0), a2, voffA);
             PG8_WAIT_V(8); PG8_WAIT_L(0); PG8_BAR; PG8_MMA(1, 0, At, B0); PG8_MMA(1, 1, At, B1); PG8_BAR; PG8_SCHED;
-            PG8_LDB(B0, 1, 0); PG8_LDB(B1, 1, 1); PG8_SCHED; PG8_LDA(At, 1, 0); PG8_STAGE(PG8_SA(0, 1), a2 + hstep, voffA);
+            PG8_LDB(B0, 1, 0); PG8_LDB(B1, 1, 1); PG8_SCHED; PG8_LDA(At, 1, 0); PG8_STAGE(PG8_SA(0, 1), a2 + hstepA, voffA);
             PG8_WAIT_V(8); PG8_WAIT_L(0); PG8_BAR; PG8_MMA(0, 0, At, B0); PG8_MMA(0, 1, At, B1); PG8_BAR; PG8_SCHED;
             PG8_LDA(At, 1, 1); PG8_STAGE(PG8_SB(1, 0), b3, voffB); PG8_STAGE(PG8_SB(1, 1), b3 + hstep, voffB); PG8_STAGE(PG8_SA(1, 0), a3, voffA);
             PG8_WAIT_V(8); PG8_WAIT_L(0); PG8_BAR; PG8_MMA(1, 0, At, B0); PG8_MMA(1, 1, At, B1); PG8_BAR; PG8_SCHED;
             } else {
-            PG8_LDB(B0, 0, 0); PG8_SCHED; PG8_LDA(At, 0, 0); PG8_STAGE(PG8_SA(1, 1), a1 + hstep, voffA);
+            PG8_LDB(B0, 0, 0); PG8_SCHED; PG8_LDA(At, 0, 0); PG8_STAGE(PG8_SA(1, 1), a1 + hstepA, voffA);
             PG8_WAIT_L(8); PG8_BAR; PG8_WAIT_L(0); PG8_MMA(0, 0, At, B0); PG8_BAR; PG8_SCHED;
             PG8_LDB(B1, 0, 1); PG8_STAGE(PG8_SB(0, 0), b2, voffB);
             PG8_BAR; PG8_WAIT_L(0); PG8_MMA(0, 1, At, B1); PG8_BAR;
@@ -250,7 +251,7 @@
             PG8_BAR; PG8_WAIT_L(0); PG8_MMA(1, 0, At, B0); PG8_BAR; PG8_SCHED;
             PG8_STAGE(PG8_SB(0, 1), b2 + hstep, voffB);
             PG8_WAIT_V(6); PG8_BAR; PG8_MMA(1, 1, At, B1); PG8_BAR;
-            PG8_LDB(B0, 1, 0); PG8_SCHED; PG8_LDA(At, 1, 0); PG8_STAGE(PG8_SA(0, 1), a2 + hstep, voffA);
+            PG8_LDB(B0, 1, 0); PG8_SCHED; PG8_LDA(At, 1, 0); PG8_STAGE(PG8_SA(0, 1), a2 + hstepA, voffA);
             PG8_WAIT_L(8); PG8_BAR; PG8_WAIT_L(0); PG8_MMA(0, 0, At, B0); PG8_BAR; PG8_SCHED;
             PG8_LDB(B1, 1, 1); PG8_STAGE(PG8_SB(1, 0), b3, voffB);
             PG8_BAR; PG8_WAIT_L(0); PG8_MMA(0, 1, At, B1); PG8_BAR;
@@ -327,10 +328,11 @@
     __syncthreads();
 }
 
+__device__ __forceinline__ int map_wup(int n) { const int pn = n >> 8, w = n & 255; return w < 128 ? 128 * pn + w : DFF + 128 * pn + (w - 128); }
 __device__ __forceinline__ int map_win(int n) { return n < 1280 ? n : (n < 3328 ? n + 24 : (n < 3352 ? n - 2048 : -1)); }
 struct TrDesc { const float* src; bf16_t* dst; int ldsrc, K, n0, k0, mode; };
 __device__ __forceinline__ void tr_load(const TrDesc& d, float (&v)[8]) {
-    const int tid = threadIdx.x, nn = tid & 63, kk0 = tid >> 6; const int n = d.n0 + nn; const int sc = (d.mode == 1) ? map_win(n) : n;
+    const int tid = threadIdx.x, nn = tid & 63, kk0 = tid >> 6; const int n = d.n0 + nn; const int sc = (d.mode == 1) ? map_win(n) : (d.mode == 2 ? map_wup(n) : n);
 #pragma unroll
     for (int i = 0; i < 8; ++i) { const int kk = kk0 + 8 * i; v[i] = (sc >= 0) ? d.src[(size_t)(d.k0 + kk) * d.ldsrc + sc] : 0.f; }
 }
@@ -367,7 +369,7 @@
     }
     if (list == 1) {
         if (v < 256) return TrDesc{p.w_out, WoutT, 1024, 1024, (v % 16) * 64, (v / 16) * 64, 0};
-        const int x = v - 256; return TrDesc{p.w_up, WupT, 5632, 1024, (x % 88) * 64, (x / 88) * 64, 0};
+        const int x = v - 256; return TrDesc{p.w_up, WupT, 5632, 1024, (x % 88) * 64, (x / 88) * 64, 2};
     }
     return TrDesc{p.w_down, WdnT, 1024, 2816, (v % 16) * 64, (v / 16) * 64, 0};
 }
@@ -1032,25 +1034,34 @@
     }
     __builtin_amdgcn_wave_barrier(); asm volatile("s_waitcnt lgkmcnt(0)" ::: "memory");
     for (int rep2 = 0; rep2 < (PROBE_DUP == 43 ? 2 : 1); ++rep2)
-    for (int i = 0; i < 8; ++i) {
-        const int tk = tw0 + i, cur = tk >> 6; unsigned key[4];
-#pragma unroll
-        for (int k = 0; k < 4; ++k) { const int j = lane + 64 * k; const bool forced = (j == 0) || (j == cur) || (j == cur - 1);
-            const float scv = forced ? 1e4f : imp[(wid * 8 + i) * 256 + j];
-            key[k] = (j <= cur) ? __float_as_uint(scv) + 1u : 0u; }
-        for (int sel = 0; sel < 16; ++sel) {
-            unsigned best = key[0] > key[1] ? key[0] : key[1]; const unsigned b2 = key[2] > key[3] ? key[2] : key[3]; best = best > b2 ? best : b2;
-            best = wave_max_u32(best);
-            int jsel = -1;
-            if (best != 0u) {
-                const unsigned long long m0 = __ballot(key[0] == best), m1 = __ballot(key[1] == best), m2 = __ballot(key[2] == best), m3 = __ballot(key[3] == best);
-                if (m0) jsel = __ffsll((long long)m0) - 1; else if (m1) jsel = 64 + __ffsll((long long)m1) - 1; else if (m2) jsel = 128 + __ffsll((long long)m2) - 1; else jsel = 192 + __ffsll((long long)m3) - 1;
+    for (int i0 = 0; i0 < 8; i0 += 4) {
+        const int cur = t0 >> 6;
+        const int nf = 1 + (cur >= 1 ? 1 : 0) + (cur >= 2 ? 1 : 0);
+        unsigned key[4][4]; int myidx[4];
+#pragma unroll
+        for (int t = 0; t < 4; ++t) { myidx[t] = (lane == 0) ? 0 : ((lane == 1 && cur >= 1) ? cur : ((lane == 2 && cur >= 2) ? cur - 1 : -1));
+#pragma unroll
+            for (int k = 0; k < 4; ++k) { const int j = lane + 64 * k; const bool forced = (j == 0) || (j == cur) || (j == cur - 1);
+                const float scv = imp[(wid * 8 + i0 + t) * 256 + j];
+                key[t][k] = (j <= cur && !forced) ? __float_as_uint(scv) + 1u : 0u; } }
+        for (int sel = nf; sel < 16; ++sel) {
+#pragma unroll
+            for (int t = 0; t < 4; ++t) {
+                unsigned best = key[t][0] > key[t][1] ? key[t][0] : key[t][1]; const unsigned b2 = key[t][2] > key[t][3] ? key[t][2] : key[t][3]; best = best > b2 ? best : b2;
+                best = wave_max_u32(best);
+                const unsigned long long m0 = __ballot(key[t][0] == best), m1 = __ballot(key[t][1] == best), m2 = __ballot(key[t][2] == best), m3 = __ballot(key[t][3] == best);
+                const int f0 = __ffsll((long long)m0) - 1, f1 = 64 + __ffsll((long long)m1) - 1, f2 = 128 + __ffsll((long long)m2) - 1, f3 = 192 + __ffsll((long long)m3) - 1;
+                int jsel = m0 ? f0 : (m1 ? f1 : (m2 ? f2 : f3));
+                jsel = best ? jsel : -1;
                 const int kl = jsel >> 6, ll = jsel & 63;
 #pragma unroll
-                for (int k = 0; k < 4; ++k) if (k == kl && lane == ll) key[k] = 0u;
+                for (int k = 0; k < 4; ++k) key[t][k] = (k == kl && lane == ll) ? 0u : key[t][k];
+                myidx[t] = (lane == sel) ? jsel : myidx[t];
             }
-            if (lane == 0) idxs[i * 16 + sel] = jsel;
-        }
+        }
+        if (lane < 16) {
+#pragma unroll
+            for (int t = 0; t < 4; ++t) idxs[(i0 + t) * 16 + lane] = myidx[t]; }
     }
     __builtin_amdgcn_wave_barrier(); asm volatile("s_waitcnt lgkmcnt(0)" ::: "memory");
     float* Mst = (float*)(lds + 155392);
@@ -1131,17 +1142,28 @@
                     OS[dt] = __builtin_amdgcn_mfma_f32_16x16x32_bf16(pa, vb, OS[dt], 0, 0, 0); } } \
         } while (0)
         const int npair = (nact + 1) >> 1;
+        unsigned short* vlA = (unsigned short*)(lds + 147584) + wid * 256;
+        unsigned short* vlJ = (unsigned short*)(lds + 156416) + wid * 256;
+        int nv = 0;
+        for (int base = 0; base < nact; base += 64) { const int a = base + lane; unsigned nib = 0u; int jj = 0;
+            if (a < nact) { jj = act[a]; nib = (unsigned)(masks[jj] >> (wid * 8)) & 0xffu; }
+            const bool has = nib != 0u; const unsigned long long bal = __ballot(has); const int pos = nv + __popcll(bal & ((1ull << lane) - 1ull));
+            if (has) { vlA[pos] = (unsigned short)(a | (nib << 8)); vlJ[pos] = (unsigned short)jj; }
+            nv += __popcll(bal); }
+        __builtin_amdgcn_wave_barrier(); asm volatile("s_waitcnt lgkmcnt(0)" ::: "memory");
+        int vptr = 0; unsigned ve = (nv > 0) ? (unsigned)vlA[0] : 0xffffu; int vj = (nv > 0) ? (int)vlJ[0] : 0;
         SEL_DMA(0, 0); if (npair > 1) SEL_DMA(1, 1); if (npair > 2) SEL_DMA(2, 2); if (npair > 3) SEL_DMA(3, 3);
         for (int it = 0; it < npair; it += 2) {
             { const int younger = (it == 0) ? npair - 2 : 0; if (younger >= 2) asm volatile("s_waitcnt vmcnt(8)" ::: "memory"); else if (younger == 1) asm volatile("s_waitcnt vmcnt(4)" ::: "memory"); else asm volatile("s_waitcnt vmcnt(0)" ::: "memory"); }
             asm volatile("" ::: "memory"); __builtin_amdgcn_s_barrier(); asm volatile("" ::: "memory");
             if (it >= 2) { if (it + 2 < npair) SEL_DMA((it + 2) & 3, it + 2); if (it + 3 < npair) SEL_DMA((it + 3) & 3, it + 3); }
-            for (int b = 0; b < 4; ++b) {
-                const int a = 2 * it + b; if (a >= nact) break;
-                const int j = act[a]; const unsigned long long mk = masks[j];
-                const unsigned nib8 = (unsigned)__builtin_amdgcn_readfirstlane((int)(unsigned)(mk >> (wid * 8))) & 0xffu;
-                if (nib8 == 0u) continue;
-                const unsigned char* Kb = lds + ((((it + (b >> 1)) & 3) * 2) + (b & 1)) * 16384; const unsigned char* Vb = Kb + 8192;
+            const int alim = 2 * it + 4;
+            for (;;) {
+                const unsigned e = (unsigned)__builtin_amdgcn_readfirstlane((int)ve); const int a = (int)(e & 0xffu);
+                if (vptr >= nv || a >= alim) break;
+                const int j = __builtin_amdgcn_readfirstlane(vj); const unsigned nib8 = e >> 8;
+                ++vptr; if (vptr < nv) { ve = vlA[vptr]; vj = vlJ[vptr]; }
+                const unsigned char* Kb = lds + ((((a >> 1) & 3) * 2) + (a & 1)) * 16384; const unsigned char* Vb = Kb + 8192;
                 if (nib8 & 0xfu) SEL_VISIT(qA, mshA, laccA, osA, tw0, nib8 & 0xfu);
                 if (nib8 >> 4) SEL_VISIT(qB, mshB, laccB, osB, tw0 + 4, nib8 >> 4);
             }
@@ -1425,7 +1447,8 @@
 __device__ __forceinline__ void phase7(const Params& p, unsigned char* lds) {
     const int tid = threadIdx.x, wid = tid >> 6, lane = tid & 63, G = gridDim.x, bid = blockIdx.x;
     float* sA = (float*)lds; float* sB = sA + 1024;
-    const float* X1 = (const float*)(p.ws + WS_X1); bf16_t* HN2 = (bf16_t*)(p.ws + WS_HN2); const float* mod = (const float*)(p.ws + WS_MOD);
+    const float* X1 = (const float*)(p.ws + WS_X1); bf16_t* HN2 = (bf16_t*)(p.ws + WS_HN2 + 4096); const float* mod = (const float*)(p.ws + WS_MOD);
+    if (bid == 0) for (int i = tid; i < 256; i += 512) ((u32x4*)(p.ws + WS_HN2))[i] = (u32x4){0u, 0u, 0u, 0u};
     int cur = -1;
     for (int u = bid; u < 256 + NB; u += G) {
         const int mr = (u < 256) ? 0 : (1 + u - 256);
@@ -1434,65 +1457,68 @@
         else if (wid == 0) { const int row = SEQ + u - 256; norm_row_store(X1 + (size_t)row * 1024, sA, sB, HN2 + (size_t)row * 1024, lane); }
     }
 }
-struct EpiUp {
+__device__ __forceinline__ f32x4 dpp_row_ror1(const f32x4 x) {
+    f32x4 r; const int lane = threadIdx.x & 63, src = (lane & 48) | ((lane - 1) & 15);
+#pragma unroll
+    for (int e = 0; e < 4; ++e) r[e] = __shfl(x[e], src);
+    return r;
+}
+__device__ __forceinline__ f32x4 dpp_row_ror2(const f32x4 x) {
+    f32x4 r; const int lane = threadIdx.x & 63, src = (lane & 48) | ((lane - 2) & 15);
+#pragma unroll
+    for (int e = 0; e < 4; ++e) r[e] = __shfl(x[e], src);
+    return r;
+}
+struct EpiUpConv {
     static constexpr bool PERM = false, AFTER_DRAIN = false;
-    unsigned char* ws; float* out;
+    unsigned char* ws; float* out; const float* conv_w; const float* conv_b;
     __device__ __forceinline__ void operator()(const f32x4 (&acc)[2][2][4][2], const pg8::Unit& u, int wr, int wc, int fr, int fq) const {
-        const int pn = u.pn; const int row0 = u.pm * 256 + wr * 64 + fr; const int cb = wc * 32 + 4 * fq;
-        bf16_t* bdst = (pn < 11) ? (bf16_t*)(ws + WS_AG) + pn * 256 : (bf16_t*)(ws + WS_AV) + (pn - 11) * 256;
-#pragma unroll
-        for (int ai = 0; ai < 2; ++ai)
-#pragma unroll
-            for (int m = 0; m < 4; ++m) { const int row = row0 + ai * 128 + m * 16;
-#pragma unroll
-                for (int bj = 0; bj < 2; ++bj)
-#pragma unroll
-                    for (int n = 0; n < 2; ++n) { const int c = cb + bj * 128 + n * 16; const f32x4 v = acc[ai][bj][m][n];
-                        u32x2 w; w.x = cvt_pk_bf16(v[0], v[1]); w.y = cvt_pk_bf16(v[2], v[3]);
-                        *(u32x2*)(bdst + (size_t)row * DFF + c) = w;
-                        if (pn < 11 && row >= SEQ - 2) *(f32x4*)(out + O_CONV_P + (size_t)(row - (SEQ - 2)) * DFF + pn * 256 + c) = v; } }
+        bf16_t* H = (bf16_t*)(ws + WS_H);
+#pragma unroll
+        for (int n = 0; n < 2; ++n) {
+            const int c = u.pn * 128 + wc * 32 + n * 16 + 4 * fq;
+            const f32x4 w0 = *(const f32x4*)(conv_w + c), w1 = *(const f32x4*)(conv_w + DFF + c), w2 = *(const f32x4*)(conv_w + 2 * DFF + c), cb = *(const f32x4*)(conv_b + c);
+#pragma unroll
+            for (int ai = 0; ai < 2; ++ai) {
+                const int tbase = u.pm * 248 + (ai * 2 + wr) * 62 - 2;
+                f32x4 r1p = (f32x4){0.f, 0.f, 0.f, 0.f}, r2p = r1p;
+#pragma unroll
+                for (int m = 0; m < 4; ++m) {
+                    const f32x4 ag = acc[ai][0][m][n], av = acc[ai][1][m][n];
+                    const f32x4 r1 = dpp_row_ror1(ag), r2 = dpp_row_ror2(ag);
+                    const f32x4 p1 = (fr == 0) ? r1p : r1, p2 = (fr < 2) ? r2p : r2;
+                    const int lr = m * 16 + fr, t = tbase + lr;
+                    float y[4];
+#pragma unroll
+                    for (int e = 0; e < 4; ++e) { const float cv = cb[e] + w0[e] * p2[e] + w1[e] * p1[e] + w2[e] * ag[e]; y[e] = cv / (1.0f + __expf(-cv)) * av[e]; }
+                    if (lr >= 2 && t < SEQ) { u32x2 w; w.x = cvt_pk_bf16(y[0], y[1]); w.y = cvt_pk_bf16(y[2], y[3]); *(u32x2*)(H + (size_t)t * DFF + c) = w;
+                        if (t >= SEQ - 2) *(f32x4*)(out + O_CONV_P + (size_t)(t - (SEQ - 2)) * DFF + c) = ag; }
+                    r1p = r1; r2p = r2;
+                }
+            }
+        }
     }
 };
 __device__ __forceinline__ void phase8(const Params& p, unsigned char* lds) {
     const int G = gridDim.x, bid = blockIdx.x;
-    const bf16_t* HN2 = (const bf16_t*)(p.ws + WS_HN2); const bf16_t* WupT = (const bf16_t*)(p.ws + WS_WUP_T);
-    {
-        pg8::Gemm g{HN2, WupT, SEQ, 5632, 1024}; pg8::StaticOrder S; S.init(SEQ, 5632, G, bid);
-        EpiUp E{p.ws, p.out};
-        pg8::gemm_phase<EpiUp, pg8::StaticOrder, true, true>((LAS unsigned char*)lds, g, S, E);
+    const bf16_t* HN2 = (const bf16_t*)(p.ws + WS_HN2 + 4096); const bf16_t* WupT = (const bf16_t*)(p.ws + WS_WUP_T);
+    constexpr int NMT = (SEQ + 247) / 248;
+    {
+        pg8::Gemm g{(const bf16_t*)(p.ws + WS_HN2), WupT, NMT * 256, 5632, 1024}; pg8::StaticOrder S; S.init(NMT * 256, 5632, G, bid);
+        EpiUpConv E{p.ws, p.out, p.conv_w, p.conv_b};
+        pg8::gemm_phase<EpiUpConv, pg8::StaticOrder, true, true, 62>((LAS unsigned char*)lds, g, S, E);
     }
     __syncthreads();
     float* ags = (float*)(p.ws + WS_AGS); float* avs = (float*)(p.ws + WS_AVS); float* out = p.out;
     for (int u = G - 1 - bid; u < 176; u += G)
         skinny32_unit(lds, HN2 + (size_t)SEQ * 1024, WupT, 1024, u * 32, [&](int m, int n, float v) {
-            if (n < DFF) { ags[(size_t)m * DFF + n] = v; out[O_CONV_S + ((size_t)m * 2 + 1) * DFF + n] = v; } else avs[(size_t)m * DFF + (n - DFF)] = v; });
-    { int nr; const int rk = idle_rank((SEQ / 256) * (5632 / 256), G, bid, nr); if (rk >= 0) tr_stream(p, lds, 2, rk, nr); }
+            const int col = 128 * (n >> 8) + (n & 127);
+            if ((n & 255) < 128) { ags[(size_t)m * DFF + col] = v; out[O_CONV_S + ((size_t)m * 2 + 1) * DFF + col] = v; } else avs[(size_t)m * DFF + col] = v; });
+    { int nr; const int rk = idle_rank(NMT * (5632 / 256), G, bid, nr); if (rk >= 0) tr_stream(p, lds, 2, rk, nr); }
 }
 __device__ __forceinline__ void phase9(const Params& p, unsigned char* lds) {
     const int G = gridDim.x, bid = blockIdx.x, tid = threadIdx.x;
-    const bf16_t* AG = (const bf16_t*)(p.ws + WS_AG); const bf16_t* AV = (const bf16_t*)(p.ws + WS_AV); bf16_t* H = (bf16_t*)(p.ws + WS_H);
     const int gt = bid * 512 + tid, GT = G * 512;
-    for (int it = gt; it < 512 * 352; it += GT) {
-        const int rb = it / 352, cg = it % 352; const int c0 = cg * 8, t0 = rb * 32;
-        float w0[8], w1[8], w2[8], cb[8], p2[8], p1[8];
-#pragma unroll
-        for (int e = 0; e < 8; ++e) { w0[e] = p.conv_w[c0 + e]; w1[e] = p.conv_w[DFF + c0 + e]; w2[e] = p.conv_w[2 * DFF + c0 + e]; cb[e] = p.conv_b[c0 + e]; p2[e] = 0.f; p1[e] = 0.f; }
-        if (t0 > 0) { const bf16x8 a = *(const bf16x8*)(AG + (size_t)(t0 - 2) * DFF + c0), b = *(const bf16x8*)(AG + (size_t)(t0 - 1) * DFF + c0);
-#pragma unroll
-            for (int e = 0; e < 8; ++e) { p2[e] = bf2f((bf16_t)a[e]); p1[e] = bf2f((bf16_t)b[e]); } }
-        for (int tb = t0; tb < t0 + 32; tb += 8) {
-            bf16x8 av8[8], vv8[8];
-#pragma unroll
-            for (int r8 = 0; r8 < 8; ++r8) { av8[r8] = *(const bf16x8*)(AG + (size_t)(tb + r8) * DFF + c0); vv8[r8] = *(const bf16x8*)(AV + (size_t)(tb + r8) * DFF + c0); }
-            __builtin_amdgcn_sched_barrier(0);
-#pragma unroll
-            for (int r8 = 0; r8 < 8; ++r8) { float y[8];
-#pragma unroll
-                for (int e = 0; e < 8; ++e) { const float ag = bf2f((bf16_t)av8[r8][e]); const float cv = cb[e] + w0[e] * p2[e] + w1[e] * p1[e] + w2[e] * ag; y[e] = cv / (1.0f + __expf(-cv)) * bf2f((bf16_t)vv8[r8][e]); p2[e] = p1[e]; p1[e] = ag; }
-                u32x4 w; w.x = cvt_pk_bf16(y[0], y[1]); w.y = cvt_pk_bf16(y[2], y[3]); w.z = cvt_pk_bf16(y[4], y[5]); w.w = cvt_pk_bf16(y[6], y[7]);
-                *(u32x4*)(H + (size_t)(tb + r8) * DFF + c0) = w; }
-        }
-    }
     const float* ags = (const float*)(p.ws + WS_AGS); const float* avs = (const float*)(p.ws + WS_AVS); bf16_t* HS = (bf16_t*)(p.ws + WS_HS);
     for (int i = gt; i < NB * DFF; i += GT) { const int b = i / DFF, c = i % DFF;
         const float cv = p.conv_b[c] + p.conv_w[c] * p.st_conv[(size_t)b * 2 * DFF + c] + p.conv_w[DFF + c] * p.st_conv[(size_t)b * 2 * DFF + DFF + c] + p.conv_w[2 * DFF + c] * ags[i];
```
